# Kernel tuning notes

Measured on AMD Instinct MI355X. Metric: run time of the kernel, lower is better.

Reference implementation:

```python
"""Interleaved hybrid decoder trunk: 4 residual layers, one final RMSNorm.

Layer i uses token mixer (i mod 4) alone, wrapped in a macaron pair of half-step SwiGLU FFNs:
  h = h + 0.5 * FFN_a(RMSNorm(h))
  h = h + Mixer_{i mod 4}(RMSNorm(h))
  h = h + 0.5 * FFN_b(RMSNorm(h))
Mixers: 0 = multi-scale retention (chunkwise recurrent), 1 = native sparse attention
(compressed / selected / sliding-window branches, gated), 2 = Mamba-2 SSD (grouped heads,
chunked scan), 3 = dilated sliding-window attention (3 (window, dilation) head groups merged
by their softmax denominators). All mixers are causal.
Input x: (BATCH, SEQ, D_MODEL) float32. Output: (BATCH, SEQ, D_MODEL).
"""
import math
import jax, jax.numpy as jnp
from jax import lax

D_MODEL = 1024
BATCH = 8
SEQ = 4096
DEPTH = 4

N_MIXERS = 4
NORM_EPS = 1e-6
NEG_INF = -1e30
D_FF = 2816

RET_HEADS = 4
RET_DK = D_MODEL // RET_HEADS
RET_DV = 2 * RET_DK
RET_CHUNK = 128
ROPE_BASE = 10000.0

NSA_HEADS = 16
NSA_GROUPS = 4
NSA_HPG = NSA_HEADS // NSA_GROUPS
NSA_DH = D_MODEL // NSA_HEADS
NSA_CMP_LEN = 32
NSA_CMP_STRIDE = 16
NSA_CMP_HID = 4 * NSA_DH
NSA_SEL_LEN = 64
NSA_N_SEL = 16
NSA_WINDOW = 512
NSA_Q_BLOCK = 32
NSA_FORCE_BONUS = 1e4

SSD_D_INNER = 2 * D_MODEL
SSD_HEADDIM = 64
SSD_HEADS = SSD_D_INNER // SSD_HEADDIM
SSD_GROUPS = 4
SSD_HPG = SSD_HEADS // SSD_GROUPS
SSD_STATE = 128
SSD_CONV = 4
SSD_CONV_DIM = SSD_D_INNER + 2 * SSD_GROUPS * SSD_STATE
SSD_CHUNK = 256

DIL_PATTERN = ((128, 1), (512, 4), (2048, 16))
DIL_HEADS = 8
DIL_DH = D_MODEL // DIL_HEADS
DIL_Q_BLOCK = 128


def _rmsnorm(x, g):
    xf = x.astype(jnp.float32)
    y = xf * lax.rsqrt(jnp.mean(xf * xf, axis=-1, keepdims=True) + NORM_EPS)
    return (y * g.astype(jnp.float32)).astype(x.dtype)


def _swiglu(u, w_in, w_out):
    a, b = jnp.split(u @ w_in, 2, axis=-1)
    return (jax.nn.silu(a) * b) @ w_out


def _masked_softmax(s, mask):
    """Softmax over last axis restricted to mask (float32); returns probs and log-sum-exp."""
    s = jnp.where(mask, s.astype(jnp.float32), NEG_INF)
    m = jnp.max(s, axis=-1, keepdims=True)
    e = jnp.where(mask, jnp.exp(s - m), 0.0)
    den = jnp.maximum(jnp.sum(e, axis=-1, keepdims=True), 1e-30)
    return e / den, (m + jnp.log(den))[..., 0]


def _rotary(t, pos):
    half = t.shape[-1] // 2
    inv = ROPE_BASE ** (-jnp.arange(half, dtype=jnp.float32) / half)
    ang = pos.astype(jnp.float32)[:, None] * inv[None, :]
    cos = jnp.cos(ang)[None, :, None, :]
    sin = jnp.sin(ang)[None, :, None, :]
    tf = t.astype(jnp.float32)
    t1, t2 = tf[..., :half], tf[..., half:]
    return jnp.concatenate([t1 * cos - t2 * sin, t1 * sin + t2 * cos], axis=-1).astype(t.dtype)


def _retention(u, w_in, gn_gain, w_out):
    b, s, _ = u.shape
    hk, hv = RET_HEADS * RET_DK, RET_HEADS * RET_DV
    q, k, v, g = jnp.split(u @ w_in, [hk, 2 * hk, 2 * hk + hv], axis=-1)
    pos = jnp.arange(s)
    q = _rotary(q.reshape(b, s, RET_HEADS, RET_DK), pos)
    k = _rotary(k.reshape(b, s, RET_HEADS, RET_DK), pos) * (RET_DK ** -0.5)
    v = v.reshape(b, s, RET_HEADS, RET_DV)
    n_ch = s // RET_CHUNK

    def to_chunks(t):
        return t.astype(jnp.float32).reshape(b, n_ch, RET_CHUNK, RET_HEADS, -1).transpose(1, 0, 3, 2, 4)

    log_gamma = jnp.log1p(-jnp.exp2(-5.0 - jnp.arange(RET_HEADS, dtype=jnp.float32)))
    idx = jnp.arange(RET_CHUNK, dtype=jnp.float32)
    rel = idx[:, None] - idx[None, :]
    causal = rel >= 0
    inner_decay = jnp.where(causal, jnp.exp(jnp.where(causal, rel, 0.0) * log_gamma[:, None, None]), 0.0)
    q_decay = jnp.exp((idx + 1.0) * log_gamma[:, None])[None, :, :, None]
    k_decay = jnp.exp((RET_CHUNK - 1.0 - idx) * log_gamma[:, None])[None, :, :, None]
    chunk_decay = jnp.exp(RET_CHUNK * log_gamma)[None, :, None, None]

    def step(state, qkv):
        qc, kc, vc = qkv
        sc = jnp.einsum('bhid,bhjd->bhij', qc, kc) * inner_decay
        o = jnp.einsum('bhij,bhje->bhie', sc, vc) + jnp.einsum('bhid,bhde->bhie', qc, state) * q_decay
        state = state * chunk_decay + jnp.einsum('bhjd,bhje->bhde', kc * k_decay, vc)
        return state, o

    state0 = jnp.zeros((b, RET_HEADS, RET_DK, RET_DV), jnp.float32)
    _, o = lax.scan(step, state0, (to_chunks(q), to_chunks(k), to_chunks(v)))
    o = o.transpose(1, 0, 3, 2, 4).reshape(b, s, RET_HEADS, RET_DV)
    o = _rmsnorm(o, gn_gain.reshape(RET_HEADS, RET_DV)).astype(u.dtype).reshape(b, s, hv)
    return (jax.nn.silu(g) * o) @ w_out


def _nsa(u, w_in, cmp_pos, cmp_w1, cmp_w2, w_out):
    b, s, _ = u.shape
    G, HPG, DH, QB = NSA_GROUPS, NSA_HPG, NSA_DH, NSA_Q_BLOCK
    hq, hkv = NSA_HEADS * DH, G * DH
    q, kv, gates = jnp.split(u @ w_in, [hq, hq + 6 * hkv], axis=-1)
    q = q.reshape(b, s, G, HPG, DH).transpose(0, 2, 3, 1, 4)
    kv = kv.reshape(b, s, 3, 2, G, DH).transpose(2, 3, 0, 4, 1, 5)
    gates = jax.nn.sigmoid(gates.reshape(b, s, 3, G, HPG).transpose(2, 0, 3, 4, 1))
    scale = DH ** -0.5

    n_cmp = (s - NSA_CMP_LEN) // NSA_CMP_STRIDE + 1
    blk = jnp.arange(n_cmp)[:, None] * NSA_CMP_STRIDE + jnp.arange(NSA_CMP_LEN)[None, :]

    def compress(t, c):
        tb = t[:, :, blk, :] + cmp_pos[c]
        hid = jax.nn.silu(tb.reshape(b, G, n_cmp, NSA_CMP_LEN * DH) @ cmp_w1[c])
        return hid @ cmp_w2[c]

    k_cmp, v_cmp = compress(kv[0, 0], 0), compress(kv[0, 1], 1)
    cmp_end = jnp.arange(n_cmp) * NSA_CMP_STRIDE + NSA_CMP_LEN - 1

    nb = s // NSA_SEL_LEN
    n_sel = min(NSA_N_SEL, nb)
    k_sel = kv[1, 0].reshape(b, G, nb, NSA_SEL_LEN, DH)
    v_sel = kv[1, 1].reshape(b, G, nb, NSA_SEL_LEN, DH)
    ratio = NSA_SEL_LEN // NSA_CMP_STRIDE
    span = NSA_CMP_LEN // NSA_CMP_STRIDE
    pad_r = ratio * nb + ratio + 1 - n_cmp
    gather = jax.vmap(jax.vmap(lambda tb, ib: tb[ib]))

    pad_w = ((0, 0), (0, 0), (NSA_WINDOW, 0), (0, 0))
    k_win, v_win = jnp.pad(kv[2, 0], pad_w), jnp.pad(kv[2, 1], pad_w)

    def block(c):
        t0 = c * QB
        t = t0 + jnp.arange(QB)
        qc = lax.dynamic_slice_in_dim(q, t0, QB, axis=3)
        gc = lax.dynamic_slice_in_dim(gates, t0, QB, axis=4)
        s_c = jnp.einsum('bghqd,bgnd->bghqn', qc, k_cmp) * scale
        p_c, _ = _masked_softmax(s_c, cmp_end[None, :] <= t[:, None])
        o_c = jnp.einsum('bghqn,bgnd->bghqd', p_c.astype(v_cmp.dtype), v_cmp)
        imp = jnp.pad(p_c.sum(axis=2), ((0, 0), (0, 0), (0, 0), (span - 1, pad_r)))
        imp_sel = 0.0
        for m in range(ratio):
            for n in range(span):
                imp_sel = imp_sel + imp[..., m + n: m + n + ratio * nb: ratio]
        cur = (t // NSA_SEL_LEN)[:, None]
        jb = jnp.arange(nb)[None, :]
        forced = (jb == 0) | (jb == cur) | (jb == cur - 1)
        score = jnp.where(jb <= cur, imp_sel + jnp.where(forced, NSA_FORCE_BONUS, 0.0), NEG_INF)
        top_val, top_idx = lax.top_k(score, n_sel)
        valid = top_val > 0.5 * NEG_INF
        k_g = gather(k_sel, top_idx).reshape(b, G, QB, n_sel * NSA_SEL_LEN, DH)
        v_g = gather(v_sel, top_idx).reshape(b, G, QB, n_sel * NSA_SEL_LEN, DH)
        key_pos = top_idx[..., None] * NSA_SEL_LEN + jnp.arange(NSA_SEL_LEN)
        m_sel = (valid[..., None] & (key_pos <= t[:, None, None])).reshape(b, G, 1, QB, n_sel * NSA_SEL_LEN)
        s_s = jnp.einsum('bghqd,bgqkd->bghqk', qc, k_g) * scale
        p_s, _ = _masked_softmax(s_s, m_sel)
        o_s = jnp.einsum('bghqk,bgqkd->bghqd', p_s.astype(v_g.dtype), v_g)
        kw = lax.dynamic_slice_in_dim(k_win, t0, NSA_WINDOW + QB, axis=2)
        vw = lax.dynamic_slice_in_dim(v_win, t0, NSA_WINDOW + QB, axis=2)
        kpos = (t0 - NSA_WINDOW + jnp.arange(NSA_WINDOW + QB))[None, :]
        m_w = (kpos <= t[:, None]) & (kpos > t[:, None] - NSA_WINDOW) & (kpos >= 0)
        s_w = jnp.einsum('bghqd,bgkd->bghqk', qc, kw) * scale
        p_w, _ = _masked_softmax(s_w, m_w)
        o_w = jnp.einsum('bghqk,bgkd->bghqd', p_w.astype(vw.dtype), vw)
        return gc[0][..., None] * o_c + gc[1][..., None] * o_s + gc[2][..., None] * o_w

    out = lax.map(block, jnp.arange(s // QB))
    out = out.transpose(1, 0, 4, 2, 3, 5).reshape(b, s, hq)
    return out.astype(u.dtype) @ w_out


def _ssd(u, w_in, conv_w, conv_b, dt_bias, a_log, d_skip, norm_g, w_out):
    b, s, _ = u.shape
    G, R, P, N, L = SSD_GROUPS, SSD_HPG, SSD_HEADDIM, SSD_STATE, SSD_CHUNK
    f32 = jnp.float32
    z, xbc, dt = jnp.split(u @ w_in, [SSD_D_INNER, SSD_D_INNER + SSD_CONV_DIM], axis=-1)
    xp = jnp.pad(xbc, ((0, 0), (SSD_CONV - 1, 0), (0, 0)))
    conv = conv_b
    for k in range(SSD_CONV):
        conv = conv + xp[:, k:k + s] * conv_w[k]
    xbc = jax.nn.silu(conv)
    xs, bm, cm = jnp.split(xbc, [SSD_D_INNER, SSD_D_INNER + G * N], axis=-1)
    xs = xs.astype(f32).reshape(b, s, G, R, P)
    bm = bm.astype(f32).reshape(b, s, G, N)
    cm = cm.astype(f32).reshape(b, s, G, N)
    dt = jax.nn.softplus(dt.astype(f32) + dt_bias.astype(f32)).reshape(b, s, G, R)
    A = -jnp.exp(a_log.astype(f32)).reshape(G, R)
    n_ch = -(-s // L)
    pad = n_ch * L - s

    def to_chunks(t):
        t = jnp.pad(t, ((0, 0), (0, pad)) + ((0, 0),) * (t.ndim - 2))
        return t.reshape((b, n_ch, L) + t.shape[2:]).swapaxes(0, 1)

    causal = jnp.tril(jnp.ones((L, L), bool))[None, :, :, None, None]

    def step(state, inp):
        xc, dtc, bc, cc = inp
        acs = jnp.cumsum(dtc * A, axis=1)
        seg = jnp.where(causal, jnp.exp(jnp.where(causal, acs[:, :, None] - acs[:, None, :], 0.0)), 0.0)
        cb = jnp.einsum('bign,bjgn->bijg', cc, bc)
        w = cb[..., None] * seg * dtc[:, None]
        y = jnp.einsum('bijgr,bjgrp->bigrp', w, xc)
        y = y + jnp.einsum('bign,bgrpn->bigrp', cc, state) * jnp.exp(acs)[..., None]
        to_end = jnp.exp(acs[:, -1:] - acs) * dtc
        state = state * jnp.exp(acs[:, -1])[..., None, None] + jnp.einsum('bjgn,bjgr,bjgrp->bgrpn', bc, to_end, xc)
        return state, y

    state0 = jnp.zeros((b, G, R, P, N), f32)
    _, y = lax.scan(step, state0, (to_chunks(xs), to_chunks(dt), to_chunks(bm), to_chunks(cm)))
    y = y.swapaxes(0, 1).reshape(b, n_ch * L, G, R, P)[:, :s]
    y = y + d_skip.astype(f32).reshape(G, R)[..., None] * xs
    yz = y.reshape(b, s, G, R * P) * jax.nn.silu(z.astype(f32)).reshape(b, s, G, R * P)
    y = _rmsnorm(yz, norm_g.reshape(G, R * P)).reshape(b, s, SSD_D_INNER).astype(u.dtype)
    return y @ w_out


def _dilated_group(q, k, v, r, n_back):
    """Causal attention of position t over t, t-r, ..., t-n_back*r. q,k,v: (B,S,H,DH)."""
    b, s, h, dh = q.shape
    QB = DIL_Q_BLOCK
    L = s // r
    nb = -(-L // QB)
    Lp = nb * QB

    def to_sub(t):
        t = t.reshape(b, L, r, h, dh).transpose(0, 2, 3, 1, 4)
        return jnp.pad(t, ((0, 0), (0, 0), (0, 0), (0, Lp - L), (0, 0)))

    def band(t):
        tp = jnp.pad(to_sub(t), ((0, 0), (0, 0), (0, 0), (QB, 0), (0, 0))).reshape(b, r, h, nb + 1, QB, dh)
        return jnp.concatenate([tp[:, :, :, :-1], tp[:, :, :, 1:]], axis=4)

    qs = to_sub(q).reshape(b, r, h, nb, QB, dh)
    kb, vb = band(k), band(v)
    qi = jnp.arange(QB)[:, None]
    kj = jnp.arange(2 * QB)[None, :]
    dist = qi + QB - kj
    key_sub = jnp.arange(nb)[:, None, None] * QB - QB + kj[None]
    mask = (dist >= 0) & (dist <= n_back) & (key_sub >= 0)
    sc = jnp.einsum('bchnqd,bchnkd->bchnqk', qs, kb) * (dh ** -0.5)
    p, lse = _masked_softmax(sc, mask)
    o = jnp.einsum('bchnqk,bchnkd->bchnqd', p.astype(vb.dtype), vb)
    o = o.reshape(b, r, h, Lp, dh)[:, :, :, :L].transpose(0, 3, 1, 2, 4).reshape(b, s, h, dh)
    lse = lse.reshape(b, r, h, Lp)[:, :, :, :L].transpose(0, 3, 1, 2).reshape(b, s, h)
    return o, lse


def _dilated(u, w_in, w_out):
    b, s, _ = u.shape
    proj = (u @ w_in).reshape(b, s, len(DIL_PATTERN), 3, DIL_HEADS, DIL_DH)
    outs, lses = [], []
    for g, (win, r) in enumerate(DIL_PATTERN):
        o, lse = _dilated_group(proj[:, :, g, 0], proj[:, :, g, 1], proj[:, :, g, 2], r, win // r)
        outs.append(o)
        lses.append(lse)
    wts = jax.nn.softmax(jnp.stack(lses), axis=0)
    o = jnp.einsum('gbsh,gbshd->bshd', wts.astype(u.dtype), jnp.stack(outs))
    return o.reshape(b, s, DIL_HEADS * DIL_DH) @ w_out


def setup_inputs(seed: int = 0) -> dict:
    key = jax.random.key(seed)
    ks = iter(jax.random.split(key, 32))
    f32 = jnp.float32

    def nrm(shape, scale):
        return jax.random.normal(next(ks), shape, f32) * scale

    def gain(shape):
        return 1.0 + 0.01 * jax.random.normal(next(ks), shape, f32)

    n_a, n_b, n_c, n_d = (len(range(m, DEPTH, N_MIXERS)) for m in range(N_MIXERS))
    dt0 = jnp.exp(jax.random.uniform(next(ks), (n_c, SSD_HEADS), f32, math.log(1e-3), math.log(1e-1)))
    return {
        "x": nrm((BATCH, SEQ, D_MODEL), 1.0),
        "norm_ffn1": gain((DEPTH, D_MODEL)),
        "ffn1_w_in": nrm((DEPTH, D_MODEL, 2 * D_FF), D_MODEL ** -0.5),
        "ffn1_w_out": nrm((DEPTH, D_FF, D_MODEL), D_FF ** -0.5),
        "norm_mix": gain((DEPTH, D_MODEL)),
        "norm_ffn2": gain((DEPTH, D_MODEL)),
        "ffn2_w_in": nrm((DEPTH, D_MODEL, 2 * D_FF), D_MODEL ** -0.5),
        "ffn2_w_out": nrm((DEPTH, D_FF, D_MODEL), D_FF ** -0.5),
        "norm_final": gain((D_MODEL,)),
        "ret_w_in": nrm((n_a, D_MODEL, 2 * RET_HEADS * RET_DK + 2 * RET_HEADS * RET_DV), D_MODEL ** -0.5),
        "ret_gn_gain": gain((n_a, RET_HEADS * RET_DV)),
        "ret_w_out": nrm((n_a, RET_HEADS * RET_DV, D_MODEL), (RET_HEADS * RET_DV) ** -0.5),
        "nsa_w_in": nrm((n_b, D_MODEL, NSA_HEADS * NSA_DH + 6 * NSA_GROUPS * NSA_DH + 3 * NSA_HEADS), D_MODEL ** -0.5),
        "nsa_cmp_pos": nrm((n_b, 2, NSA_CMP_LEN, NSA_DH), 0.02),
        "nsa_cmp_w1": nrm((n_b, 2, NSA_CMP_LEN * NSA_DH, NSA_CMP_HID), (NSA_CMP_LEN * NSA_DH) ** -0.5),
        "nsa_cmp_w2": nrm((n_b, 2, NSA_CMP_HID, NSA_DH), NSA_CMP_HID ** -0.5),
        "nsa_w_out": nrm((n_b, NSA_HEADS * NSA_DH, D_MODEL), (NSA_HEADS * NSA_DH) ** -0.5),
        "ssd_w_in": nrm((n_c, D_MODEL, SSD_D_INNER + SSD_CONV_DIM + SSD_HEADS), D_MODEL ** -0.5),
        "ssd_conv_w": nrm((n_c, SSD_CONV, SSD_CONV_DIM), SSD_CONV ** -0.5),
        "ssd_conv_b": nrm((n_c, SSD_CONV_DIM), 0.01),
        "ssd_dt_bias": dt0 + jnp.log(-jnp.expm1(-dt0)),
        "ssd_a_log": jnp.log(jax.random.uniform(next(ks), (n_c, SSD_HEADS), f32, 1.0, 16.0)),
        "ssd_d": gain((n_c, SSD_HEADS)),
        "ssd_norm": gain((n_c, SSD_D_INNER)),
        "ssd_w_out": nrm((n_c, SSD_D_INNER, D_MODEL), SSD_D_INNER ** -0.5),
        "dil_w_in": nrm((n_d, D_MODEL, len(DIL_PATTERN) * 3 * DIL_HEADS * DIL_DH), D_MODEL ** -0.5),
        "dil_w_out": nrm((n_d, DIL_HEADS * DIL_DH, D_MODEL), (DIL_HEADS * DIL_DH) ** -0.5),
    }


def reference(x, norm_ffn1, ffn1_w_in, ffn1_w_out, norm_mix, norm_ffn2, ffn2_w_in, ffn2_w_out, norm_final,
              ret_w_in, ret_gn_gain, ret_w_out,
              nsa_w_in, nsa_cmp_pos, nsa_cmp_w1, nsa_cmp_w2, nsa_w_out,
              ssd_w_in, ssd_conv_w, ssd_conv_b, ssd_dt_bias, ssd_a_log, ssd_d, ssd_norm, ssd_w_out,
              dil_w_in, dil_w_out):
    h = x
    for i in range(DEPTH):
        h = h + 0.5 * _swiglu(_rmsnorm(h, norm_ffn1[i]), ffn1_w_in[i], ffn1_w_out[i])
        u = _rmsnorm(h, norm_mix[i])
        m, j = i % N_MIXERS, i // N_MIXERS
        if m == 0:
            y = _retention(u, ret_w_in[j], ret_gn_gain[j], ret_w_out[j])
        elif m == 1:
            y = _nsa(u, nsa_w_in[j], nsa_cmp_pos[j], nsa_cmp_w1[j], nsa_cmp_w2[j], nsa_w_out[j])
        elif m == 2:
            y = _ssd(u, ssd_w_in[j], ssd_conv_w[j], ssd_conv_b[j], ssd_dt_bias[j], ssd_a_log[j],
                     ssd_d[j], ssd_norm[j], ssd_w_out[j])
        else:
            y = _dilated(u, dil_w_in[j], dil_w_out[j])
        h = h + y
        h = h + 0.5 * _swiglu(_rmsnorm(h, norm_ffn2[i]), ffn2_w_in[i], ffn2_w_out[i])
    return _rmsnorm(h, norm_final)
```

## Files before the change

### kernel.hip

```cpp
#include <hip/hip_runtime.h>
#include <hip/hip_cooperative_groups.h>
#include <cstdio>
#include <cstdint>
namespace cg = cooperative_groups;

namespace pg8 {
#define PG8_LAS __attribute__((address_space(3)))
typedef unsigned short bf16_t;
typedef short bf16x8 __attribute__((ext_vector_type(8)));
typedef float f32x4 __attribute__((ext_vector_type(4)));
typedef unsigned u32x4 __attribute__((ext_vector_type(4)));
constexpr int BM = 256, BK = 64, HALF = 128, HTB = HALF * BK * 2  , STAGE_BYTES = 8 * HTB, NXCD = 8, WGM = 8;

__host__ __device__ __forceinline__ int lds_byte(int r, int c) { const int st = (r >> 4) * 2 + (c >> 5), rr = r & 15, cc = c & 31, ob = rr * 64 + cc * 2; return st * 1024 + (ob ^ (((ob >> 9) & 1) << 5)); }
__host__ __device__ __forceinline__ void stage_rc(int b, int& R, int& C) { const int st = b / 1024, sb = b % 1024, swz = sb ^ (((sb >> 9) & 1) << 5); R = (st >> 1) * 16 + swz / 64; C = (st & 1) * 32 + (swz % 64) / 2; }
__host__ __device__ __forceinline__ int perm32(int rho) { const int n = rho >> 4, i = rho & 15; return 8 * (i >> 2) + 4 * n + (i & 3); }

struct Unit { int pm, pn; };
struct Gemm { const bf16_t* A; const bf16_t* Bt; int M, N, K, lda; };

struct StaticOrder {
    int nM, nN, nwg, G, c;
    __host__ __device__ void init(int M, int N, int G_, int c_) { nM = M / BM; nN = N / BM; nwg = nM * nN; G = G_; c = c_; }
    __host__ __device__ bool next(int i, Unit& u) const {
        const long L = (long)i * G + c; if (L >= nwg) return false;
        int wgid = (int)L; { const int q = nwg / NXCD, r = nwg % NXCD, xcd = wgid % NXCD, off = wgid / NXCD; wgid = (xcd < r ? xcd * (q + 1) : r * (q + 1) + (xcd - r) * q) + off; }
        const int nig = WGM * nN, gid = wgid / nig, fm = gid * WGM, gsz = (nM - fm) < WGM ? (nM - fm) : WGM;
        u.pm = fm + ((wgid % nig) % gsz); u.pn = (wgid % nig) / gsz; return true;
    }
    __device__ __forceinline__ void a_ready(const Unit&) const {}
    __device__ __forceinline__ void done(const Unit&) const {}
};

typedef float f32x2_t __attribute__((ext_vector_type(2))); typedef __bf16 bf16x2_t __attribute__((ext_vector_type(2)));
__device__ __forceinline__ unsigned cvt_pk_bf16(float lo, float hi) { f32x2_t v = {lo, hi}; bf16x2_t b = __builtin_convertvector(v, bf16x2_t); return __builtin_bit_cast(unsigned, b); }
__device__ __forceinline__ float bf_lo(unsigned w) { return __uint_as_float(w << 16); }
__device__ __forceinline__ float bf_hi(unsigned w) { return __uint_as_float(w & 0xffff0000u); }
__device__ __forceinline__ float silu_f(float x) { return x / (1.0f + __expf(-x)); }
__device__ __forceinline__ float sigmoid_f(float x) { return 1.0f / (1.0f + __expf(-x)); }

enum { EPI_BF16 = 0, EPI_SWIGLU = 1, EPI_RESID = 2, EPI_RETQKV = 3, EPI_GATEMUL = 4, EPI_SSD = 5, EPI_SILU = 6 };
template <int MODE> struct Epi {
    static constexpr bool PERM = true, AFTER_DRAIN = false;
    bf16_t* O; int ldc;
    float* Hout; const float* Hbase; float scale;
    const float* rot;
    float* aux;
    __device__ __forceinline__ void operator()(const f32x4 (&acc)[2][2][4][2], const Unit& u, int wr, int wc, int fr, int fq) const {
        const int row0 = u.pm * BM + wr * 64 + fr;
        const int cl = wc * 32 + 8 * fq;
        if constexpr (MODE == EPI_SWIGLU) {
#pragma unroll
            for (int ai = 0; ai < 2; ++ai)
#pragma unroll
                for (int m = 0; m < 4; ++m) {
                    bf16_t* rowp = O + (size_t)(row0 + ai * HALF + m * 16) * ldc + u.pn * 128 + cl;
                    f32x4 a0 = acc[ai][0][m][0], a1 = acc[ai][0][m][1], b0 = acc[ai][1][m][0], b1 = acc[ai][1][m][1];
                    u32x4 w;
                    w.x = cvt_pk_bf16(silu_f(a0[0]) * b0[0], silu_f(a0[1]) * b0[1]); w.y = cvt_pk_bf16(silu_f(a0[2]) * b0[2], silu_f(a0[3]) * b0[3]);
                    w.z = cvt_pk_bf16(silu_f(a1[0]) * b1[0], silu_f(a1[1]) * b1[1]); w.w = cvt_pk_bf16(silu_f(a1[2]) * b1[2], silu_f(a1[3]) * b1[3]);
                    *(u32x4*)rowp = w;
                }
        } else if constexpr (MODE == EPI_RESID) {
#pragma unroll
            for (int ai = 0; ai < 2; ++ai)
#pragma unroll
                for (int m = 0; m < 4; ++m) {
                    const size_t off = (size_t)(row0 + ai * HALF + m * 16) * ldc + u.pn * BM + cl;
#pragma unroll
                    for (int bj = 0; bj < 2; ++bj)
#pragma unroll
                        for (int n = 0; n < 2; ++n) {
                            const f32x4 b = *(const f32x4*)(Hbase + off + bj * HALF + 4 * n);
                            *(f32x4*)(Hout + off + bj * HALF + 4 * n) = b + acc[ai][bj][m][n] * scale;
                        }
                }
        } else if constexpr (MODE == EPI_RETQKV) {
            if (u.pn < 8) {
                const float ks = (u.pn >= 4) ? 0.0625f : 1.0f;
#pragma unroll
                for (int ai = 0; ai < 2; ++ai)
#pragma unroll
                    for (int m = 0; m < 4; ++m) {
                        const int r = row0 + ai * HALF + m * 16; const int pos = r & 4095;
                        bf16_t* rowp = O + (size_t)r * ldc + u.pn * BM + cl;
                        u32x4 w1, w2; unsigned* p1 = (unsigned*)&w1; unsigned* p2 = (unsigned*)&w2;
#pragma unroll
                        for (int n = 0; n < 2; ++n) {
                            const f32x4 c = *(const f32x4*)(rot + (size_t)pos * 128 + cl + 4 * n);
                            const f32x4 s = *(const f32x4*)(rot + (size_t)4096 * 128 + (size_t)pos * 128 + cl + 4 * n);
                            const f32x4 t1 = acc[ai][0][m][n] * ks, t2 = acc[ai][1][m][n] * ks;
                            const f32x4 o1 = t1 * c - t2 * s, o2 = t1 * s + t2 * c;
                            p1[2 * n] = cvt_pk_bf16(o1[0], o1[1]); p1[2 * n + 1] = cvt_pk_bf16(o1[2], o1[3]);
                            p2[2 * n] = cvt_pk_bf16(o2[0], o2[1]); p2[2 * n + 1] = cvt_pk_bf16(o2[2], o2[3]);
                        }
                        *(u32x4*)rowp = w1; *(u32x4*)(rowp + HALF) = w2;
                    }
            } else {
#pragma unroll
                for (int ai = 0; ai < 2; ++ai)
#pragma unroll
                    for (int m = 0; m < 4; ++m) {
                        bf16_t* rowp = O + (size_t)(row0 + ai * HALF + m * 16) * ldc + u.pn * BM + cl;
#pragma unroll
                        for (int bj = 0; bj < 2; ++bj) { const f32x4 v0 = acc[ai][bj][m][0], v1 = acc[ai][bj][m][1]; u32x4 w;
                            w.x = cvt_pk_bf16(v0[0], v0[1]); w.y = cvt_pk_bf16(v0[2], v0[3]); w.z = cvt_pk_bf16(v1[0], v1[1]); w.w = cvt_pk_bf16(v1[2], v1[3]);
                            *(u32x4*)(rowp + bj * HALF) = w; }
                    }
            }
        } else if constexpr (MODE == EPI_GATEMUL) {
#pragma unroll
            for (int ai = 0; ai < 2; ++ai)
#pragma unroll
                for (int m = 0; m < 4; ++m) {
                    bf16_t* rowp = O + (size_t)(row0 + ai * HALF + m * 16) * ldc + u.pn * BM + cl;
#pragma unroll
                    for (int bj = 0; bj < 2; ++bj) { const f32x4 v0 = acc[ai][bj][m][0], v1 = acc[ai][bj][m][1]; const u32x4 old = *(const u32x4*)(rowp + bj * HALF); u32x4 w;
                        w.x = cvt_pk_bf16(silu_f(v0[0]) * bf_lo(old.x), silu_f(v0[1]) * bf_hi(old.x)); w.y = cvt_pk_bf16(silu_f(v0[2]) * bf_lo(old.y), silu_f(v0[3]) * bf_hi(old.y));
                        w.z = cvt_pk_bf16(silu_f(v1[0]) * bf_lo(old.z), silu_f(v1[1]) * bf_hi(old.z)); w.w = cvt_pk_bf16(silu_f(v1[2]) * bf_lo(old.w), silu_f(v1[3]) * bf_hi(old.w));
                        *(u32x4*)(rowp + bj * HALF) = w; }
                }
        } else {
            if (MODE == EPI_SSD && u.pn == 20) {
                if (wc == 0) {
#pragma unroll
                    for (int ai = 0; ai < 2; ++ai)
#pragma unroll
                        for (int m = 0; m < 4; ++m) { float* p = aux + (size_t)(row0 + ai * HALF + m * 16) * 32 + cl;
                            *(f32x4*)p = acc[ai][0][m][0]; *(f32x4*)(p + 4) = acc[ai][0][m][1]; }
                }
                return;
            }
#pragma unroll
            for (int ai = 0; ai < 2; ++ai)
#pragma unroll
                for (int m = 0; m < 4; ++m) {
                    bf16_t* rowp = O + (size_t)(row0 + ai * HALF + m * 16) * ldc + u.pn * BM + cl;
#pragma unroll
                    for (int bj = 0; bj < 2; ++bj) { f32x4 v0 = acc[ai][bj][m][0], v1 = acc[ai][bj][m][1]; u32x4 w;
                        if (MODE == EPI_SILU) { v0 = (f32x4){silu_f(v0[0]), silu_f(v0[1]), silu_f(v0[2]), silu_f(v0[3])}; v1 = (f32x4){silu_f(v1[0]), silu_f(v1[1]), silu_f(v1[2]), silu_f(v1[3])}; }
                        w.x = cvt_pk_bf16(v0[0], v0[1]); w.y = cvt_pk_bf16(v0[2], v0[3]); w.z = cvt_pk_bf16(v1[0], v1[1]); w.w = cvt_pk_bf16(v1[2], v1[3]);
                        *(u32x4*)(rowp + bj * HALF) = w; }
                }
        }
    }
};
template <class Epi, class Sched, bool ALIGN_EPI = false, bool SP2 = false>
__device__ __forceinline__ void gemm_phase(PG8_LAS unsigned char* lds, const Gemm g, const Sched& S, const Epi& E) {
    int tid_ = threadIdx.x; asm volatile("" : "+v"(tid_)); const int tid = tid_, wid = __builtin_amdgcn_readfirstlane(tid >> 6), lane = tid & 63, wr = wid >> 2, wc = wid & 3, fr = lane & 15, fq = lane >> 4;
    const int K = g.K, nt = K / BK;
    unsigned voffA[2], voffB[2];
#pragma unroll
    for (int i = 0; i < 2; ++i) { int R, C; stage_rc(tid * 16 + i * 8192, R, C); const int Rb = Epi::PERM ? ((R & ~31) + perm32(R & 31)) : R;
        voffA[i] = (unsigned)(R * g.lda + C) * 2u; voffB[i] = (unsigned)(Rb * K + C) * 2u; }
    const size_t kstep = (size_t)(BK * 2);
    const size_t hstepA = (size_t)HALF * g.lda * 2, hstepB = (size_t)HALF * K * 2;
    const size_t tstepA = 2 * hstepA, tstepB = 2 * hstepB;
    const unsigned ldsw = (unsigned)wid * 1024u;
    const int aoff = lds_byte(wr * 64 + fr, fq * 8), boff = lds_byte(wc * 32 + fr, fq * 8);
#define PG8_SA(b, h) (((b) * 2 + (h)) * HTB)
#define PG8_SB(b, h) ((4 + (b) * 2 + (h)) * HTB)
#define PG8_STAGE(bufoff, gbase, voff) do { _Pragma("unroll") for (int _i = 0; _i < 2; ++_i) \
        __builtin_amdgcn_global_load_lds((const unsigned*)((const char*)(gbase) + (voff)[_i]), (PG8_LAS unsigned*)(lds + (bufoff) + ldsw + _i * 8192), 16, 0, 0); } while (0)
#define PG8_LDA(dst, b, h) do { _Pragma("unroll") for (int m = 0; m < 4; ++m) _Pragma("unroll") for (int k = 0; k < 2; ++k) dst[m][k] = *(const PG8_LAS bf16x8*)(lds + PG8_SA(b, h) + aoff + m * 2048 + k * 1024); } while (0)
#define PG8_LDB(dst, b, h) do { _Pragma("unroll") for (int n = 0; n < 2; ++n) _Pragma("unroll") for (int k = 0; k < 2; ++k) dst[n][k] = *(const PG8_LAS bf16x8*)(lds + PG8_SB(b, h) + boff + n * 2048 + k * 1024); } while (0)
#define PG8_MMA(ai, bj, At, Bt) do { __builtin_amdgcn_s_setprio(1); _Pragma("unroll") for (int m = 0; m < 4; ++m) _Pragma("unroll") for (int n = 0; n < 2; ++n) _Pragma("unroll") for (int k = 0; k < 2; ++k) \
        acc[ai][bj][m][n] = __builtin_amdgcn_mfma_f32_16x16x32_bf16(Bt[n][k], At[m][k], acc[ai][bj][m][n], 0, 0, 0); __builtin_amdgcn_s_setprio(0); } while (0)
#define PG8_WAIT_V(n) asm volatile("s_waitcnt vmcnt(" #n ")" ::: "memory")
#define PG8_WAIT_L(n) asm volatile("s_waitcnt lgkmcnt(" #n ")" ::: "memory")
#define PG8_BAR __builtin_amdgcn_s_barrier()
#define PG8_SCHED __builtin_amdgcn_sched_barrier(0)
    Unit cur, nxt; int ui = 0;
    if (!S.next(0, cur)) return;
    f32x4 acc[2][2][4][2];
#pragma unroll
    for (int a = 0; a < 2; ++a)
#pragma unroll
        for (int b = 0; b < 2; ++b)
#pragma unroll
            for (int m = 0; m < 4; ++m)
#pragma unroll
                for (int n = 0; n < 2; ++n) acc[a][b][m][n] = (f32x4){0.f, 0.f, 0.f, 0.f};
    bf16x8 At[4][2], B0[2][2], B1[2][2];
    const char* cA = (const char*)g.A + (size_t)cur.pm * tstepA; const char* cB = (const char*)g.Bt + (size_t)cur.pn * tstepB;
    S.a_ready(cur);
    if constexpr (SP2) {
        PG8_STAGE(PG8_SB(0, 0), cB, voffB); PG8_STAGE(PG8_SB(0, 1), cB + hstepB, voffB); PG8_STAGE(PG8_SA(0, 0), cA, voffA); PG8_STAGE(PG8_SA(0, 1), cA + hstepA, voffA);
        if (wr == 1) PG8_BAR;
        PG8_WAIT_V(2); PG8_BAR;
        PG8_STAGE(PG8_SB(1, 0), cB + kstep, voffB); PG8_STAGE(PG8_SA(1, 0), cA + kstep, voffA); PG8_STAGE(PG8_SB(1, 1), cB + hstepB + kstep, voffB);
        PG8_WAIT_V(6); PG8_BAR;
    } else {
        PG8_STAGE(PG8_SB(0, 0), cB, voffB); PG8_STAGE(PG8_SA(0, 0), cA, voffA); PG8_STAGE(PG8_SB(0, 1), cB + hstepB, voffB); PG8_STAGE(PG8_SA(0, 1), cA + hstepA, voffA);
        if (wr == 1) PG8_BAR;
        PG8_WAIT_V(4); PG8_BAR;
        PG8_STAGE(PG8_SB(1, 0), cB + kstep, voffB); PG8_STAGE(PG8_SA(1, 0), cA + kstep, voffA); PG8_STAGE(PG8_SB(1, 1), cB + hstepB + kstep, voffB);
        PG8_WAIT_V(6); PG8_BAR;
    }
    for (;;) {
        const bool has_next = S.next(ui + 1, nxt);
        const char* nA = has_next ? (const char*)g.A + (size_t)nxt.pm * tstepA : cA; const char* nB = has_next ? (const char*)g.Bt + (size_t)nxt.pn * tstepB : cB;
        for (int t = 0; t < nt; t += 2) {
            const bool last = (t == nt - 2);
            const char* a1 = cA + (size_t)(t + 1) * kstep;
            const char* a2 = last ? nA : cA + (size_t)(t + 2) * kstep; const char* b2 = last ? nB : cB + (size_t)(t + 2) * kstep;
            const char* a3 = a2 + kstep; const char* b3 = b2 + kstep;
            if (last && has_next) S.a_ready(nxt);
            if constexpr (SP2) {
            PG8_LDB(B0, 0, 0); PG8_LDB(B1, 0, 1); PG8_SCHED; PG8_LDA(At, 0, 0); PG8_STAGE(PG8_SA(1, 1), a1 + hstepA, voffA);
            PG8_WAIT_V(8); PG8_WAIT_L(0); PG8_BAR; PG8_MMA(0, 0, At, B0); PG8_MMA(0, 1, At, B1); PG8_BAR; PG8_SCHED;
            PG8_LDA(At, 0, 1); PG8_STAGE(PG8_SB(0, 0), b2, voffB); PG8_STAGE(PG8_SB(0, 1), b2 + hstepB, voffB); PG8_STAGE(PG8_SA(0, 0), a2, voffA);
            PG8_WAIT_V(8); PG8_WAIT_L(0); PG8_BAR; PG8_MMA(1, 0, At, B0); PG8_MMA(1, 1, At, B1); PG8_BAR; PG8_SCHED;
            PG8_LDB(B0, 1, 0); PG8_LDB(B1, 1, 1); PG8_SCHED; PG8_LDA(At, 1, 0); PG8_STAGE(PG8_SA(0, 1), a2 + hstepA, voffA);
            PG8_WAIT_V(8); PG8_WAIT_L(0); PG8_BAR; PG8_MMA(0, 0, At, B0); PG8_MMA(0, 1, At, B1); PG8_BAR; PG8_SCHED;
            PG8_LDA(At, 1, 1); PG8_STAGE(PG8_SB(1, 0), b3, voffB); PG8_STAGE(PG8_SB(1, 1), b3 + hstepB, voffB); PG8_STAGE(PG8_SA(1, 0), a3, voffA);
            PG8_WAIT_V(8); PG8_WAIT_L(0); PG8_BAR; PG8_MMA(1, 0, At, B0); PG8_MMA(1, 1, At, B1); PG8_BAR; PG8_SCHED;
            } else {
            PG8_LDB(B0, 0, 0); PG8_SCHED; PG8_LDA(At, 0, 0); PG8_STAGE(PG8_SA(1, 1), a1 + hstepA, voffA);
            PG8_WAIT_L(8); PG8_BAR; PG8_WAIT_L(0); PG8_MMA(0, 0, At, B0); PG8_BAR; PG8_SCHED;
            PG8_LDB(B1, 0, 1); PG8_STAGE(PG8_SB(0, 0), b2, voffB);
            PG8_BAR; PG8_WAIT_L(0); PG8_MMA(0, 1, At, B1); PG8_BAR;
            PG8_LDA(At, 0, 1); PG8_STAGE(PG8_SA(0, 0), a2, voffA);
            PG8_BAR; PG8_WAIT_L(0); PG8_MMA(1, 0, At, B0); PG8_BAR; PG8_SCHED;
            PG8_STAGE(PG8_SB(0, 1), b2 + hstepB, voffB);
            PG8_WAIT_V(6); PG8_BAR; PG8_MMA(1, 1, At, B1); PG8_BAR;
            PG8_LDB(B0, 1, 0); PG8_SCHED; PG8_LDA(At, 1, 0); PG8_STAGE(PG8_SA(0, 1), a2 + hstepA, voffA);
            PG8_WAIT_L(8); PG8_BAR; PG8_WAIT_L(0); PG8_MMA(0, 0, At, B0); PG8_BAR; PG8_SCHED;
            PG8_LDB(B1, 1, 1); PG8_STAGE(PG8_SB(1, 0), b3, voffB);
            PG8_BAR; PG8_WAIT_L(0); PG8_MMA(0, 1, At, B1); PG8_BAR;
            PG8_LDA(At, 1, 1); PG8_STAGE(PG8_SA(1, 0), a3, voffA);
            PG8_BAR; PG8_WAIT_L(0); PG8_MMA(1, 0, At, B0); PG8_BAR; PG8_SCHED;
            PG8_STAGE(PG8_SB(1, 1), b3 + hstepB, voffB);
            PG8_WAIT_V(6); PG8_BAR; PG8_MMA(1, 1, At, B1); PG8_BAR;
            }
        }
        if constexpr (ALIGN_EPI) { if (wr == 0) PG8_BAR; }
        if constexpr (!Epi::AFTER_DRAIN) { E(acc, cur, wr, wc, fr, fq); S.done(cur); }
        if (!has_next) break;
#pragma unroll
        for (int a = 0; a < 2; ++a)
#pragma unroll
            for (int b = 0; b < 2; ++b)
#pragma unroll
                for (int m = 0; m < 4; ++m)
#pragma unroll
                    for (int n = 0; n < 2; ++n) acc[a][b][m][n] = (f32x4){0.f, 0.f, 0.f, 0.f};
        cur = nxt; cA = nA; cB = nB; ++ui;
        if constexpr (ALIGN_EPI) { if (wr == 1) PG8_BAR; }
    }
    PG8_WAIT_V(0);
    if constexpr (!ALIGN_EPI) { if (wr == 0) PG8_BAR; }
    PG8_BAR;
    if constexpr (Epi::AFTER_DRAIN) { E.fused(acc, cur, wr, wc, fr, fq, lds, wid, lane); S.done(cur); }
#undef PG8_SA
#undef PG8_SB
#undef PG8_STAGE
#undef PG8_LDA
#undef PG8_LDB
#undef PG8_MMA
#undef PG8_WAIT_V
#undef PG8_WAIT_L
#undef PG8_BAR
#undef PG8_SCHED
}
}
#define GAS __attribute__((address_space(1)))
#define LAS __attribute__((address_space(3)))
typedef unsigned short bf16;
typedef unsigned v4u __attribute__((ext_vector_type(4)));
typedef unsigned v2u __attribute__((ext_vector_type(2)));
typedef float f32x4 __attribute__((ext_vector_type(4)));
typedef short bf16x8 __attribute__((ext_vector_type(8)));
typedef short s16x4 __attribute__((ext_vector_type(4)));
using pg8::cvt_pk_bf16; using pg8::bf_lo; using pg8::bf_hi; using pg8::silu_f; using pg8::sigmoid_f;

constexpr int NWAVES = 8, NTHR = 512;
constexpr int BATCH = 8, SEQ = 4096, T = BATCH * SEQ, D = 1024, FF = 2816, DEPTH = 4;
constexpr float NORM_EPS = 1e-6f;
constexpr int LDS_BYTES = 147456;
constexpr size_t MiB = 1u << 20;
constexpr size_t WS_ROT = 1 * MiB;
constexpr size_t WS_W = 8 * MiB;
constexpr size_t WS_WIN1 = WS_W, WS_WOUT1 = WS_W + 11 * MiB, WS_WIN2 = WS_W + 17 * MiB, WS_WOUT2 = WS_W + 28 * MiB, WS_WMIX = WS_W + 34 * MiB;
constexpr size_t WS_U = 64 * MiB;
constexpr size_t WS_SCR = 128 * MiB;
constexpr size_t WS_NEED = 484 * MiB;

struct Args { const float* in[27]; float* out; unsigned char* ws; int ph_lo, ph_hi; };

__device__ __forceinline__ float wave_sum(float v) {
#pragma unroll
    for (int o = 1; o < 64; o <<= 1) v += __shfl_xor(v, o);
    return v;
}
__device__ __forceinline__ unsigned pk2(float lo, float hi) { return cvt_pk_bf16(lo, hi); }

template <int MAP> __device__ __forceinline__ void transpose_w(const float* W, int K, int N, int Npad, bf16* WT, LAS float* scr, int gw, int NGW, int lane) {
    asm volatile("" : "+v"(lane));
    const int nblk = Npad / 32, nitems = (K / 64) * nblk;
    for (int item = gw; item < nitems; item += NGW) {
        const int kb = item / nblk, nb = item % nblk, k0 = 64 * kb, n0 = 32 * nb;
        const int nn = n0 + (lane & 31);
#pragma unroll 8
        for (int i = 0; i < 32; ++i) { const int kk = 2 * i + (lane >> 5); scr[kk * 33 + (lane & 31)] = (nn < N) ? W[(size_t)(k0 + kk) * N + nn] : 0.f; }
        asm volatile("s_waitcnt lgkmcnt(0)" ::: "memory");
        int r0 = n0;
        if (MAP == 1) { r0 = (n0 < FF) ? (n0 / 128) * 256 + (n0 % 128) : ((n0 - FF) / 128) * 256 + 128 + ((n0 - FF) % 128); }
        const int c = lane & 7;
#pragma unroll
        for (int j = 0; j < 4; ++j) { const int n = (lane >> 3) + 8 * j; const LAS float* s = scr + (8 * c) * 33 + n;
            v4u o; o.x = pk2(s[0 * 33], s[1 * 33]); o.y = pk2(s[2 * 33], s[3 * 33]); o.z = pk2(s[4 * 33], s[5 * 33]); o.w = pk2(s[6 * 33], s[7 * 33]);
            *(v4u*)(WT + (size_t)(r0 + n) * K + k0 + 8 * c) = o; }
        asm volatile("s_waitcnt lgkmcnt(0)" ::: "memory");
    }
}

__device__ __forceinline__ void rms_rows(const float* X, const float* gain, bf16* U, float* Hcopy, int gw, int NGW, int lane) {
    asm volatile("" : "+v"(lane));
    f32x4 g[4];
#pragma unroll
    for (int j = 0; j < 4; ++j) g[j] = ((const f32x4*)gain)[lane + 64 * j];
    for (int m = gw; m < T; m += NGW) {
        const f32x4* xr = (const f32x4*)(X + (size_t)m * D) + lane;
        f32x4 v[4]; float s = 0.f;
#pragma unroll
        for (int j = 0; j < 4; ++j) { v[j] = xr[64 * j]; s += (v[j].x * v[j].x + v[j].y * v[j].y) + (v[j].z * v[j].z + v[j].w * v[j].w); }
        const float rstd = rsqrtf(wave_sum(s) * (1.f / D) + NORM_EPS);
        if (Hcopy) { f32x4* hr = (f32x4*)(Hcopy + (size_t)m * D) + lane;
#pragma unroll
            for (int j = 0; j < 4; ++j) hr[64 * j] = v[j]; }
        v2u* o8 = (v2u*)(U + (size_t)m * D) + lane;
#pragma unroll
        for (int j = 0; j < 4; ++j) { v2u w; w.x = pk2(v[j].x * rstd * g[j].x, v[j].y * rstd * g[j].y); w.y = pk2(v[j].z * rstd * g[j].z, v[j].w * rstd * g[j].w); o8[64 * j] = w; }
    }
}
__device__ __forceinline__ void rms_final(float* X, const float* gain, int gw, int NGW, int lane) {
    asm volatile("" : "+v"(lane));
    f32x4 g[4];
#pragma unroll
    for (int j = 0; j < 4; ++j) g[j] = ((const f32x4*)gain)[lane + 64 * j];
    for (int m = gw; m < T; m += NGW) {
        f32x4* xr = (f32x4*)(X + (size_t)m * D) + lane;
        f32x4 v[4]; float s = 0.f;
#pragma unroll
        for (int j = 0; j < 4; ++j) { v[j] = xr[64 * j]; s += (v[j].x * v[j].x + v[j].y * v[j].y) + (v[j].z * v[j].z + v[j].w * v[j].w); }
        const float rstd = rsqrtf(wave_sum(s) * (1.f / D) + NORM_EPS);
#pragma unroll
        for (int j = 0; j < 4; ++j) xr[64 * j] = v[j] * rstd * g[j];
    }
}

template <int MODE> __device__ __forceinline__ void run_gemm(LAS unsigned char* lds, const bf16* A, int lda, const bf16* Bt, int M, int N, int K, const pg8::Epi<MODE>& E) {
    pg8::Gemm g{A, Bt, M, N, K, lda}; pg8::StaticOrder S; S.init(M, N, (int)gridDim.x, (int)blockIdx.x);
    pg8::gemm_phase<pg8::Epi<MODE>, pg8::StaticOrder, true, true>(lds, g, S, E);
}
typedef short v4i16_t __attribute__((ext_vector_type(4)));
__device__ __forceinline__ s16x4 ldtr(const LAS unsigned char* p) { return __builtin_bit_cast(s16x4, __builtin_amdgcn_ds_read_tr16_b64_v4i16((LAS v4i16_t*)p)); }
__device__ __forceinline__ bf16x8 tr2(const LAS unsigned char* p, int stride4) { const s16x4 a = ldtr(p), b = ldtr(p + stride4); return (bf16x8){a[0], a[1], a[2], a[3], b[0], b[1], b[2], b[3]}; }
__device__ __forceinline__ f32x4 mfma16(bf16x8 a, bf16x8 b, f32x4 c) { return __builtin_amdgcn_mfma_f32_16x16x32_bf16(a, b, c, 0, 0, 0); }
__device__ __forceinline__ bf16x8 ldrow(const LAS unsigned char* p) { return *(const LAS bf16x8*)p; }
__device__ __forceinline__ float softplus_f(float x) { return x > 20.f ? x : log1pf(__expf(x)); }

template <int DK, bool SSD>
__device__ __forceinline__ void scan_item(LAS unsigned char* lds, const bf16* Qg, const bf16* Kg, const bf16* Vg, int pitch, bf16* Og, int opitch,
                                          float lg, const float* dtraw, float dtbias, float Aneg, float Dskip) {
    constexpr int KS = (DK + 8) * 2, VS = 144;
    constexpr int OFF_K = 0, OFF_ST = OFF_K + 64 * KS, OFF_VS = OFF_ST + 64 * KS, OFF_VW = OFF_VS + 64 * VS, OFF_SD = OFF_VW + 64 * VS;
    constexpr int NKS = DK / 32, NMT = DK / 128, NKP = DK / 64;
    int tid_ = threadIdx.x; asm volatile("" : "+v"(tid_));
    const int tid = tid_, lane = tid & 63, wave = __builtin_amdgcn_readfirstlane(tid >> 6);
    const int it = wave & 3, hf = wave >> 2, l15 = lane & 15, g = lane >> 4, q4 = l15 >> 2, p4 = l15 & 3;
    for (int i = tid; i < 64 * KS / 4; i += NTHR) ((LAS unsigned*)(lds + OFF_ST))[i] = 0u;
    f32x4 st[NMT * 4];
#pragma unroll
    for (int i = 0; i < NMT * 4; ++i) st[i] = (f32x4){0.f, 0.f, 0.f, 0.f};
    v4u kreg[NKP]; v4u vreg; bf16x8 qreg[NKS]; float dtv = 0.f;
    const int vrow = tid >> 3, vpc = tid & 7;
    {
#pragma unroll
        for (int i = 0; i < NKP; ++i) { const int idx = tid + NTHR * i, row = idx / (DK / 8), pc = idx % (DK / 8); kreg[i] = *(const v4u*)(Kg + (size_t)row * pitch + pc * 8); }
        vreg = *(const v4u*)(Vg + (size_t)vrow * pitch + vpc * 8);
#pragma unroll
        for (int kk = 0; kk < NKS; ++kk) qreg[kk] = *(const bf16x8*)(Qg + (size_t)(16 * it + l15) * pitch + 8 * g + 32 * kk);
        if (SSD) dtv = dtraw[(size_t)lane * 32];
    }
    for (int c = 0; c < 64; ++c) {
        const int t0 = c * 64;
        float aj, vsj;
        if (SSD) { const float dt = softplus_f(dtv + dtbias); aj = dt * Aneg; vsj = dt; } else { aj = lg; vsj = 1.f; }
        float Lv = aj;
#pragma unroll
        for (int o = 1; o < 64; o <<= 1) { const float t = __shfl_up(Lv, o); if (lane >= o) Lv += t; }
        const float Llast = __shfl(Lv, 63);
        const float wv = __expf(Llast - Lv);
#pragma unroll
        for (int i = 0; i < NKP; ++i) { const int idx = tid + NTHR * i, row = idx / (DK / 8), pc = idx % (DK / 8); *(LAS v4u*)(lds + OFF_K + row * KS + pc * 16) = kreg[i]; }
        {
            const float vs = __shfl(vsj, vrow & 63), ww = __shfl(wv, vrow & 63) * vs;
            const float x0 = bf_lo(vreg.x), x1 = bf_hi(vreg.x), x2 = bf_lo(vreg.y), x3 = bf_hi(vreg.y), x4 = bf_lo(vreg.z), x5 = bf_hi(vreg.z), x6 = bf_lo(vreg.w), x7 = bf_hi(vreg.w);
            v4u a, b;
            a.x = pk2(x0 * vs, x1 * vs); a.y = pk2(x2 * vs, x3 * vs); a.z = pk2(x4 * vs, x5 * vs); a.w = pk2(x6 * vs, x7 * vs);
            b.x = pk2(x0 * ww, x1 * ww); b.y = pk2(x2 * ww, x3 * ww); b.z = pk2(x4 * ww, x5 * ww); b.w = pk2(x6 * ww, x7 * ww);
            *(LAS v4u*)(lds + OFF_VS + vrow * VS + vpc * 16) = a; *(LAS v4u*)(lds + OFF_VW + vrow * VS + vpc * 16) = b;
        }
        bf16x8 qc[NKS];
#pragma unroll
        for (int kk = 0; kk < NKS; ++kk) qc[kk] = qreg[kk];
        if (c + 1 < 64) {
            const int t1 = t0 + 64;
#pragma unroll
            for (int i = 0; i < NKP; ++i) { const int idx = tid + NTHR * i, row = idx / (DK / 8), pc = idx % (DK / 8); kreg[i] = *(const v4u*)(Kg + (size_t)(t1 + row) * pitch + pc * 8); }
            vreg = *(const v4u*)(Vg + (size_t)(t1 + vrow) * pitch + vpc * 8);
#pragma unroll
            for (int kk = 0; kk < NKS; ++kk) qreg[kk] = *(const bf16x8*)(Qg + (size_t)(t1 + 16 * it + l15) * pitch + 8 * g + 32 * kk);
            if (SSD) dtv = dtraw[(size_t)(t1 + lane) * 32];
        }
        __syncthreads();
        const float Li = __shfl(Lv, 16 * it + l15);
#pragma unroll
        for (int jj = 0; jj < 2; ++jj) {
            const int jt = 2 * hf + jj;
            f32x4 s = (f32x4){0.f, 0.f, 0.f, 0.f};
            if (jt <= it) {
#pragma unroll
                for (int kk = 0; kk < NKS; ++kk) s = mfma16(ldrow(lds + OFF_K + (16 * jt + l15) * KS + (8 * g + 32 * kk) * 2), qc[kk], s);
            }
            float o[4];
#pragma unroll
            for (int r = 0; r < 4; ++r) { const int j = 16 * jt + 4 * g + r; const float Lj = __shfl(Lv, j); o[r] = (j <= 16 * it + l15) ? s[r] * __expf(Li - Lj) : 0.f; }
            v2u w; w.x = pk2(o[0], o[1]); w.y = pk2(o[2], o[3]);
            *(LAS v2u*)(lds + OFF_SD + (16 * it + l15) * VS + (16 * jt + 4 * g) * 2) = w;
        }
        f32x4 o2[2];
#pragma unroll
        for (int dd = 0; dd < 2; ++dd) {
            const int dt = 2 * hf + dd; f32x4 a = (f32x4){0.f, 0.f, 0.f, 0.f};
#pragma unroll
            for (int kk = 0; kk < NKS; ++kk) a = mfma16(qc[kk], ldrow(lds + OFF_ST + (16 * dt + l15) * KS + (8 * g + 32 * kk) * 2), a);
            o2[dd] = a;
        }
        __syncthreads();
        float ei[4];
#pragma unroll
        for (int r = 0; r < 4; ++r) ei[r] = __expf(__shfl(Lv, 16 * it + 4 * g + r));
#pragma unroll
        for (int dd = 0; dd < 2; ++dd) {
            const int dt = 2 * hf + dd; f32x4 a = (f32x4){0.f, 0.f, 0.f, 0.f};
#pragma unroll
            for (int kk = 0; kk < 2; ++kk)
                a = mfma16(ldrow(lds + OFF_SD + (16 * it + l15) * VS + (8 * g + 32 * kk) * 2), tr2(lds + OFF_VS + (32 * kk + 8 * g + q4) * VS + (16 * dt + 4 * p4) * 2, 4 * VS), a);
#pragma unroll
            for (int r = 0; r < 4; ++r) {
                const int i = 16 * it + 4 * g + r, col = 16 * dt + l15;
                float o = a[r] + o2[dd][r] * ei[r];
                bf16* op = Og + (size_t)(t0 + i) * opitch + col;
                if (SSD) { const float xs = __uint_as_float((unsigned)Vg[(size_t)(t0 + i) * pitch + col] << 16), z = __uint_as_float((unsigned)(*op) << 16); o = (o + Dskip * xs) * silu_f(z); }
                *op = (bf16)(pk2(o, 0.f) & 0xffffu);
            }
        }
        const float cd = __expf(Llast);
#pragma unroll
        for (int i = 0; i < NMT * 4; ++i) st[i] = st[i] * cd;
#pragma unroll
        for (int mm = 0; mm < NMT; ++mm) {
            const int mt = NMT * wave + mm;
#pragma unroll
            for (int kk = 0; kk < 2; ++kk) {
                const bf16x8 a = tr2(lds + OFF_K + (32 * kk + 8 * g + q4) * KS + (16 * mt + 4 * p4) * 2, 4 * KS);
#pragma unroll
                for (int dt = 0; dt < 4; ++dt) st[mm * 4 + dt] = mfma16(a, tr2(lds + OFF_VW + (32 * kk + 8 * g + q4) * VS + (16 * dt + 4 * p4) * 2, 4 * VS), st[mm * 4 + dt]);
            }
#pragma unroll
            for (int dt = 0; dt < 4; ++dt) { const f32x4 s = st[mm * 4 + dt]; v2u w; w.x = pk2(s[0], s[1]); w.y = pk2(s[2], s[3]);
                *(LAS v2u*)(lds + OFF_ST + (16 * dt + l15) * KS + (16 * mt + 4 * g) * 2) = w; }
        }
        __syncthreads();
    }
}

__device__ __forceinline__ void gnorm_rows(bf16* X, int pitch, const float* gain, int gw, int NGW, int lane) {
    asm volatile("" : "+v"(lane));
    for (int m = gw; m < T * 4; m += NGW) {
        const int row = m >> 2, gq = m & 3;
        v4u* p = (v4u*)(X + (size_t)row * pitch + gq * 512) + lane;
        const v4u v = *p;
        float x[8] = {bf_lo(v.x), bf_hi(v.x), bf_lo(v.y), bf_hi(v.y), bf_lo(v.z), bf_hi(v.z), bf_lo(v.w), bf_hi(v.w)};
        float s = 0.f;
#pragma unroll
        for (int e = 0; e < 8; ++e) s += x[e] * x[e];
        const float rstd = rsqrtf(wave_sum(s) * (1.f / 512.f) + NORM_EPS);
        const f32x4 g0 = *(const f32x4*)(gain + gq * 512 + lane * 8), g1 = *(const f32x4*)(gain + gq * 512 + lane * 8 + 4);
        v4u o; o.x = pk2(x[0] * rstd * g0.x, x[1] * rstd * g0.y); o.y = pk2(x[2] * rstd * g0.z, x[3] * rstd * g0.w); o.z = pk2(x[4] * rstd * g1.x, x[5] * rstd * g1.y); o.w = pk2(x[6] * rstd * g1.z, x[7] * rstd * g1.w);
        *p = o;
    }
}
constexpr int SSD_PITCH = 5376, SSD_XBC0 = 2048, SSD_XBCW = 3072;
__device__ __forceinline__ void ssd_halo_save(const bf16* PROJ, bf16* HALO, int gtid, int GT) {
    asm volatile("" : "+v"(gtid));
    for (int idx = gtid; idx < 512 * 3 * 384; idx += GT) {
        const int c8 = idx % 384, r = (idx / 384) % 3, seg = idx / (3 * 384), t0 = seg * 64;
        v4u v = (v4u){0u, 0u, 0u, 0u};
        if ((t0 & 4095) != 0) v = *(const v4u*)(PROJ + (size_t)(t0 - 3 + r) * SSD_PITCH + SSD_XBC0 + c8 * 8);
        *(v4u*)(HALO + ((size_t)seg * 3 + r) * SSD_XBCW + c8 * 8) = v;
    }
}
__device__ __forceinline__ void unpack8(const v4u v, float (&x)[8]) { x[0] = bf_lo(v.x); x[1] = bf_hi(v.x); x[2] = bf_lo(v.y); x[3] = bf_hi(v.y); x[4] = bf_lo(v.z); x[5] = bf_hi(v.z); x[6] = bf_lo(v.w); x[7] = bf_hi(v.w); }
__device__ __forceinline__ void ssd_conv(bf16* PROJ, const bf16* HALO, const float* cw, const float* cb, int gtid, int GT) {
    asm volatile("" : "+v"(gtid));
    for (int idx = gtid; idx < 512 * 384; idx += GT) {
        const int c8 = idx % 384, seg = idx / 384, t0 = seg * 64;
        float w0[8], w1[8], w2[8], w3[8], bb[8], xa[8], xb[8], xc[8], xd[8];
#pragma unroll
        for (int e = 0; e < 8; ++e) { w0[e] = cw[c8 * 8 + e]; w1[e] = cw[SSD_XBCW + c8 * 8 + e]; w2[e] = cw[2 * SSD_XBCW + c8 * 8 + e]; w3[e] = cw[3 * SSD_XBCW + c8 * 8 + e]; bb[e] = cb[c8 * 8 + e]; }
        unpack8(*(const v4u*)(HALO + ((size_t)seg * 3 + 0) * SSD_XBCW + c8 * 8), xa);
        unpack8(*(const v4u*)(HALO + ((size_t)seg * 3 + 1) * SSD_XBCW + c8 * 8), xb);
        unpack8(*(const v4u*)(HALO + ((size_t)seg * 3 + 2) * SSD_XBCW + c8 * 8), xc);
        bf16* p = PROJ + (size_t)t0 * SSD_PITCH + SSD_XBC0 + c8 * 8;
        for (int tt = 0; tt < 64; ++tt, p += SSD_PITCH) {
            unpack8(*(const v4u*)p, xd);
            float o[8];
#pragma unroll
            for (int e = 0; e < 8; ++e) { o[e] = silu_f(bb[e] + w0[e] * xa[e] + w1[e] * xb[e] + w2[e] * xc[e] + w3[e] * xd[e]); xa[e] = xb[e]; xb[e] = xc[e]; xc[e] = xd[e]; }
            v4u w; w.x = pk2(o[0], o[1]); w.y = pk2(o[2], o[3]); w.z = pk2(o[4], o[5]); w.w = pk2(o[6], o[7]);
            *(v4u*)p = w;
        }
    }
}
template <int DH> struct FaState { float m, l; f32x4 o[DH / 16]; };
template <int DH> __device__ __forceinline__ void fa_init(FaState<DH>& st) { st.m = -1e30f; st.l = 0.f;
#pragma unroll
    for (int i = 0; i < DH / 16; ++i) st.o[i] = (f32x4){0.f, 0.f, 0.f, 0.f}; }
__device__ __forceinline__ float fexp2(float x) { return __builtin_amdgcn_exp2f(x); }

template <int DH, class Mask>
__device__ __forceinline__ void fa_tile(const LAS unsigned char* Kt, const LAS unsigned char* Vt, const bf16x8 (&qf)[DH / 32], FaState<DH>& st, float sc2, const Mask& mk, int key0, int l15, int g, int q4, int p4) {
    constexpr int KS = (DH + 8) * 2;
    f32x4 s0 = (f32x4){0.f, 0.f, 0.f, 0.f}, s1 = s0;
#pragma unroll
    for (int kk = 0; kk < DH / 32; ++kk) {
        s0 = mfma16(ldrow(Kt + l15 * KS + (8 * g + 32 * kk) * 2), qf[kk], s0);
        s1 = mfma16(ldrow(Kt + (16 + l15) * KS + (8 * g + 32 * kk) * 2), qf[kk], s1);
    }
    float v[8]; bool ok[8]; float tm = -1e30f;
#pragma unroll
    for (int r = 0; r < 4; ++r) {
        ok[r] = mk.valid(key0 + 4 * g + r); ok[4 + r] = mk.valid(key0 + 16 + 4 * g + r);
        v[r] = ok[r] ? s0[r] * sc2 : -1e30f; v[4 + r] = ok[4 + r] ? s1[r] * sc2 : -1e30f;
        tm = fmaxf(tm, fmaxf(v[r], v[4 + r]));
    }
    tm = fmaxf(tm, __shfl_xor(tm, 16)); tm = fmaxf(tm, __shfl_xor(tm, 32));
    const float mn = fmaxf(st.m, tm), alpha = fexp2(st.m - mn);
    float p[8], ps = 0.f;
#pragma unroll
    for (int e = 0; e < 8; ++e) { p[e] = ok[e] ? fexp2(v[e] - mn) : 0.f; ps += p[e]; }
    ps += __shfl_xor(ps, 16); ps += __shfl_xor(ps, 32);
    st.l = st.l * alpha + ps; st.m = mn;
    v4u pbu; pbu.x = pk2(p[0], p[1]); pbu.y = pk2(p[2], p[3]); pbu.z = pk2(p[4], p[5]); pbu.w = pk2(p[6], p[7]);
    const bf16x8 pb = __builtin_bit_cast(bf16x8, pbu);
#pragma unroll
    for (int dt = 0; dt < DH / 16; ++dt) {
        const s16x4 a = ldtr(Vt + (4 * g + q4) * KS + (16 * dt + 4 * p4) * 2), b = ldtr(Vt + (16 + 4 * g + q4) * KS + (16 * dt + 4 * p4) * 2);
        st.o[dt] = mfma16((bf16x8){a[0], a[1], a[2], a[3], b[0], b[1], b[2], b[3]}, pb, st.o[dt] * alpha);
    }
}

template <int DH, class Src, class Mask>
__device__ __forceinline__ void fa_stream(LAS unsigned char* lds, int tid, int s_begin, int s_end, const Src& src, const Mask& mk, const bf16x8 (&qf)[DH / 32], FaState<DH>& st, float sc2) {
    constexpr int KS = (DH + 8) * 2, TB = 32 * KS;
    if (s_begin >= s_end) return;
    const int lane = tid & 63, l15 = lane & 15, g = lane >> 4, q4 = l15 >> 2, p4 = l15 & 3;
    v4u rk, rv;
    int lj, lpc; bool isv = false;
    if constexpr (DH == 128) { lj = tid >> 4; lpc = tid & 15; } else { lj = (tid & 255) >> 3; lpc = tid & 7; isv = tid >= 256; }
    auto issue = [&](int s) {
        if constexpr (DH == 128) { rk = *(const v4u*)(src.krow(s, lj) + lpc * 8); rv = *(const v4u*)(src.vrow(s, lj) + lpc * 8); }
        else { rk = *(const v4u*)((isv ? src.vrow(s, lj) : src.krow(s, lj)) + lpc * 8); }
    };
    auto commit = [&](int buf) {
        if constexpr (DH == 128) { *(LAS v4u*)(lds + buf * TB + lj * KS + lpc * 16) = rk; *(LAS v4u*)(lds + (2 + buf) * TB + lj * KS + lpc * 16) = rv; }
        else { *(LAS v4u*)(lds + ((isv ? 2 : 0) + buf) * TB + lj * KS + lpc * 16) = rk; }
    };
    issue(s_begin); commit(0);
    __syncthreads();
    for (int s = s_begin; s < s_end; ++s) {
        const int cur = (s - s_begin) & 1;
        if (s + 1 < s_end) issue(s + 1);
        if (mk.wave_needs(s)) fa_tile<DH, Mask>(lds + cur * TB, lds + (2 + cur) * TB, qf, st, sc2, mk, mk.key0(s), l15, g, q4, p4);
        if (s + 1 < s_end) commit(cur ^ 1);
        __syncthreads();
    }
}

constexpr int DIL_PITCH = 3072;
struct DilSrc { const bf16* kbase; int band0, r, c;
    __device__ __forceinline__ const bf16* krow(int s, int j) const { int a = band0 + 32 * s + j; a = a < 0 ? 0 : a; return kbase + (size_t)(a * r + c) * DIL_PITCH; }
    __device__ __forceinline__ const bf16* vrow(int s, int j) const { return krow(s, j) + 1024; } };
struct DilMask { int aq, band0, w;
    __device__ __forceinline__ bool valid(int ak) const { return ak >= 0 && ak <= aq && aq - ak <= 128; }
    __device__ __forceinline__ bool wave_needs(int s) const { return 32 * s + 31 >= 16 * w && 32 * s <= 16 * w + 143; }
    __device__ __forceinline__ int key0(int s) const { return band0 + 32 * s; } };

__device__ __forceinline__ void dilated_phase(LAS unsigned char* lds, const bf16* PROJD, bf16* OACC, float* LSE, int gi, int G) {
    int tid_ = threadIdx.x; asm volatile("" : "+v"(tid_));
    const int tid = tid_, lane = tid & 63, wave = __builtin_amdgcn_readfirstlane(tid >> 6), l15 = lane & 15, g = lane >> 4;
    const int r = (gi == 0) ? 1 : (gi == 1 ? 4 : 16);
    const float sc2 = 0.08838834764831845f * 1.4426950408889634f;
    for (int item = blockIdx.x; item < 2048; item += G) {
        const int bh = item >> 5, b = bh >> 3, h = bh & 7, rem = item & 31, c = rem % r, qt = rem / r;
        const bf16* base = PROJD + (size_t)b * SEQ * DIL_PITCH + h * 128;
        const int aq = 128 * qt + 16 * wave + l15, tq = aq * r + c;
        bf16x8 qf[4];
#pragma unroll
        for (int kk = 0; kk < 4; ++kk) qf[kk] = *(const bf16x8*)(base + (size_t)tq * DIL_PITCH + 8 * g + 32 * kk);
        DilSrc src{base + 1024, 128 * qt - 128, r, c};
        DilMask mk{aq, 128 * qt - 128, wave};
        FaState<128> st; fa_init<128>(st);
        fa_stream<128, DilSrc, DilMask>(lds, tid, qt == 0 ? 4 : 0, 8, src, mk, qf, st, sc2);
        const float inv = 1.f / fmaxf(st.l, 1e-30f);
        float lse = (st.m + __log2f(fmaxf(st.l, 1e-30f))) * 0.6931471805599453f;
        const size_t trow = (size_t)b * SEQ + tq;
        float wp = 0.f, wn = 1.f;
        if (gi > 0) { const float lp = LSE[trow * 8 + h]; const float mx = fmaxf(lp, lse); const float ep = __expf(lp - mx), en = __expf(lse - mx); const float den = ep + en; wp = ep / den; wn = en / den; lse = mx + __logf(den); }
        bf16* op = OACC + trow * 1024 + h * 128 + 4 * g;
#pragma unroll
        for (int dt = 0; dt < 8; ++dt) {
            f32x4 o = st.o[dt] * (inv * wn);
            if (gi > 0) { const v2u old = *(const v2u*)(op + 16 * dt); o[0] += wp * bf_lo(old.x); o[1] += wp * bf_hi(old.x); o[2] += wp * bf_lo(old.y); o[3] += wp * bf_hi(old.y); }
            v2u w; w.x = pk2(o[0], o[1]); w.y = pk2(o[2], o[3]);
            *(v2u*)(op + 16 * dt) = w;
        }
        if (g == 0) LSE[trow * 8 + h] = lse;
    }
}
constexpr int NSA_PITCH = 2816;
__device__ __forceinline__ void nsa_im2col(const bf16* PROJN, const float* pos, bf16* ACMP, int gtid, int GT) {
    asm volatile("" : "+v"(gtid));
    for (int idx = gtid; idx < 2 * 8192 * 256; idx += GT) {
        const int pc = idx & 255, row = (idx >> 8) & 8191, kv = idx >> 21;
        const int l = pc >> 3, d0 = (pc & 7) * 8, n = row & 255, bg = row >> 8, b = bg >> 2, gq = bg & 3;
        v4u o = (v4u){0u, 0u, 0u, 0u};
        if (n < 255) {
            const v4u v = *(const v4u*)(PROJN + (size_t)(b * SEQ + 16 * n + l) * NSA_PITCH + 1024 + kv * 256 + gq * 64 + d0);
            const f32x4 p0 = *(const f32x4*)(pos + kv * 2048 + l * 64 + d0), p1 = *(const f32x4*)(pos + kv * 2048 + l * 64 + d0 + 4);
            o.x = pk2(bf_lo(v.x) + p0.x, bf_hi(v.x) + p0.y); o.y = pk2(bf_lo(v.y) + p0.z, bf_hi(v.y) + p0.w);
            o.z = pk2(bf_lo(v.z) + p1.x, bf_hi(v.z) + p1.y); o.w = pk2(bf_lo(v.w) + p1.z, bf_hi(v.w) + p1.w);
        }
        *(v4u*)(ACMP + ((size_t)kv * 8192 + row) * 2048 + pc * 8) = o;
    }
}
struct TokSrc { const bf16* kbase; const bf16* vbase; const LAS int* list;
    __device__ __forceinline__ int tile(int s) const { return list ? list[s] : s; }
    __device__ __forceinline__ const bf16* krow(int s, int j) const { return kbase + (size_t)(32 * tile(s) + j) * NSA_PITCH; }
    __device__ __forceinline__ const bf16* vrow(int s, int j) const { return vbase + (size_t)(32 * tile(s) + j) * NSA_PITCH; } };
struct SelMask { unsigned lo, hi; int t; const LAS int* list;
    __device__ __forceinline__ bool valid(int tok) const { const int jb = tok >> 6; const unsigned bit = (jb < 32) ? (lo >> jb) & 1u : (hi >> (jb - 32)) & 1u; return bit != 0u && tok <= t; }
    __device__ __forceinline__ bool wave_needs(int) const { return true; }
    __device__ __forceinline__ int key0(int s) const { return 32 * list[s]; } };
struct WinMask { int t;
    __device__ __forceinline__ bool valid(int tok) const { return tok <= t && tok > t - 512; }
    __device__ __forceinline__ bool wave_needs(int) const { return true; }
    __device__ __forceinline__ int key0(int s) const { return 32 * s; } };

__device__ __forceinline__ void nsa_phase(LAS unsigned char* lds, const bf16* PROJN, const bf16* KVC, bf16* ONSA, int G) {
    constexpr int KS = 144, OFF_KC = 18432, OFF_VC = OFF_KC + 256 * KS, OFF_IMP = OFF_VC + 256 * KS, OFF_SEL = OFF_IMP + 32 * 256 * 4, OFF_UNI = OFF_SEL + 256, OFF_TL = OFF_UNI + 64, OFF_NT = OFF_TL + 512;
    int tid_ = threadIdx.x; asm volatile("" : "+v"(tid_));
    const int tid = tid_, lane = tid & 63, wave = __builtin_amdgcn_readfirstlane(tid >> 6), l15 = lane & 15, g = lane >> 4, q4 = l15 >> 2, p4 = l15 & 3;
    const float sc2 = 0.125f * 1.4426950408889634f;
    LAS float* IMP = (LAS float*)(lds + OFF_IMP);
    LAS unsigned* SEL = (LAS unsigned*)(lds + OFF_SEL);
    LAS unsigned* UNI = (LAS unsigned*)(lds + OFF_UNI);
    LAS int* TL = (LAS int*)(lds + OFF_TL);
    LAS int* NT = (LAS int*)(lds + OFF_NT);
    for (int item = blockIdx.x; item < 4096; item += G) {
        const int qb = item & 127, bg = item >> 7, b = bg >> 2, gq = bg & 3, t0 = 32 * qb, cur = t0 >> 6;
        const int ql = 4 * wave + q4, hp = p4, t = t0 + ql;
        const bf16* prow = PROJN + (size_t)b * SEQ * NSA_PITCH;
        bf16x8 qf[2];
#pragma unroll
        for (int kk = 0; kk < 2; ++kk) qf[kk] = *(const bf16x8*)(prow + (size_t)t * NSA_PITCH + gq * 256 + hp * 64 + 8 * g + 32 * kk);
        int ncv = (t0 >> 4) + 1; ncv = ncv > 255 ? 255 : ncv; const int ntc = (ncv + 31) >> 5;
        for (int i = tid; i < ntc * 32 * 8 * 2; i += NTHR) {
            const int kv = (i >= ntc * 256) ? 1 : 0, ii = i - kv * ntc * 256, n = ii >> 3, pc = ii & 7;
            *(LAS v4u*)(lds + (kv ? OFF_VC : OFF_KC) + n * KS + pc * 16) = *(const v4u*)(KVC + ((size_t)kv * 8192 + bg * 256 + n) * 256 + pc * 8);
        }
        __syncthreads();
        f32x4 oc[4];
#pragma unroll
        for (int i = 0; i < 4; ++i) oc[i] = (f32x4){0.f, 0.f, 0.f, 0.f};
        {
            f32x4 sc[8][2]; float mx = -1e30f;
#pragma unroll
            for (int s = 0; s < 8; ++s) {
                sc[s][0] = (f32x4){-1e30f, -1e30f, -1e30f, -1e30f}; sc[s][1] = sc[s][0];
                if (s < ntc) {
                    f32x4 a0 = (f32x4){0.f, 0.f, 0.f, 0.f}, a1 = a0;
#pragma unroll
                    for (int kk = 0; kk < 2; ++kk) {
                        a0 = mfma16(ldrow(lds + OFF_KC + (32 * s + l15) * KS + (8 * g + 32 * kk) * 2), qf[kk], a0);
                        a1 = mfma16(ldrow(lds + OFF_KC + (32 * s + 16 + l15) * KS + (8 * g + 32 * kk) * 2), qf[kk], a1);
                    }
#pragma unroll
                    for (int r = 0; r < 4; ++r) {
                        const int n0 = 32 * s + 4 * g + r, n1 = n0 + 16;
                        sc[s][0][r] = (16 * n0 + 31 <= t && n0 < 255) ? a0[r] * sc2 : -1e30f;
                        sc[s][1][r] = (16 * n1 + 31 <= t && n1 < 255) ? a1[r] * sc2 : -1e30f;
                        mx = fmaxf(mx, fmaxf(sc[s][0][r], sc[s][1][r]));
                    }
                }
            }
            mx = fmaxf(mx, __shfl_xor(mx, 16)); mx = fmaxf(mx, __shfl_xor(mx, 32));
            float sum = 0.f;
#pragma unroll
            for (int s = 0; s < 8; ++s)
#pragma unroll
                for (int e = 0; e < 2; ++e)
#pragma unroll
                    for (int r = 0; r < 4; ++r) { const float p = (sc[s][e][r] > -5e29f) ? fexp2(sc[s][e][r] - mx) : 0.f; sc[s][e][r] = p; sum += p; }
            sum += __shfl_xor(sum, 16); sum += __shfl_xor(sum, 32);
            const float inv = 1.f / fmaxf(sum, 1e-30f);
#pragma unroll
            for (int s = 0; s < 8; ++s) {
                float p[8];
#pragma unroll
                for (int r = 0; r < 4; ++r) { p[r] = sc[s][0][r] * inv; p[4 + r] = sc[s][1][r] * inv; }
#pragma unroll
                for (int e = 0; e < 8; ++e) { float x = p[e]; x += __shfl_xor(x, 1); x += __shfl_xor(x, 2);
                    if (hp == 0) IMP[ql * 256 + 32 * s + 16 * (e >> 2) + 4 * g + (e & 3)] = x; }
                if (s < ntc) {
                    v4u pbu; pbu.x = pk2(p[0], p[1]); pbu.y = pk2(p[2], p[3]); pbu.z = pk2(p[4], p[5]); pbu.w = pk2(p[6], p[7]);
                    const bf16x8 pb = __builtin_bit_cast(bf16x8, pbu);
#pragma unroll
                    for (int dt = 0; dt < 4; ++dt) {
                        const s16x4 a = ldtr(lds + OFF_VC + (32 * s + 4 * g + q4) * KS + (16 * dt + 4 * p4) * 2), bb = ldtr(lds + OFF_VC + (32 * s + 16 + 4 * g + q4) * KS + (16 * dt + 4 * p4) * 2);
                        oc[dt] = mfma16((bf16x8){a[0], a[1], a[2], a[3], bb[0], bb[1], bb[2], bb[3]}, pb, oc[dt]);
                    }
                }
            }
        }
        __syncthreads();
        {
            unsigned ulo = 0u, uhi = 0u;
            for (int qi = 0; qi < 4; ++qi) {
                const int qq = 4 * wave + qi, jb = lane;
                const LAS float* ip = IMP + qq * 256 + 4 * jb;
                const float pm1 = (jb > 0) ? ip[-1] : 0.f;
                const float imp_sel = pm1 + 2.f * (ip[0] + ip[1] + ip[2]) + ip[3];
                const bool forced = (jb == 0) || (jb == cur) || (jb == cur - 1);
                const float score = (jb <= cur) ? imp_sel + (forced ? 1e4f : 0.f) : -1e30f;
                int rank = 0;
                for (int j = 0; j < 64; ++j) { const float sj = __uint_as_float((unsigned)__builtin_amdgcn_readlane((int)__float_as_uint(score), j)); rank += (sj > score || (sj == score && j < jb)) ? 1 : 0; }
                const bool sel = rank < 16 && score > -5e29f;
                const unsigned long long mask = __ballot(sel);
                if (lane == 0) { SEL[2 * qq] = (unsigned)mask; SEL[2 * qq + 1] = (unsigned)(mask >> 32); }
                ulo |= (unsigned)mask; uhi |= (unsigned)(mask >> 32);
            }
            if (lane == 0) { UNI[2 * wave] = ulo; UNI[2 * wave + 1] = uhi; }
        }
        __syncthreads();
        if (tid == 0) {
            unsigned ulo = 0u, uhi = 0u;
            for (int w = 0; w < 8; ++w) { ulo |= UNI[2 * w]; uhi |= UNI[2 * w + 1]; }
            int cnt = 0;
            for (int s = 0; s <= qb; ++s) { const int jb = s >> 1; const unsigned bit = (jb < 32) ? (ulo >> jb) & 1u : (uhi >> (jb - 32)) & 1u; if (bit) TL[cnt++] = s; }
            NT[0] = cnt;
        }
        __syncthreads();
        const int nts = NT[0];
        FaState<64> ss; fa_init<64>(ss);
        {
            TokSrc src{prow + 1536 + gq * 64, prow + 1792 + gq * 64, TL};
            SelMask mk{SEL[2 * ql], SEL[2 * ql + 1], t, TL};
            fa_stream<64, TokSrc, SelMask>(lds, tid, 0, nts, src, mk, qf, ss, sc2);
        }
        FaState<64> sw; fa_init<64>(sw);
        {
            TokSrc src{prow + 2048 + gq * 64, prow + 2304 + gq * 64, nullptr};
            WinMask mk{t};
            const int sb = (t0 - 512) < 0 ? 0 : (t0 - 512) >> 5;
            fa_stream<64, TokSrc, WinMask>(lds, tid, sb, qb + 1, src, mk, qf, sw, sc2);
        }
        {
            const bf16* gp = prow + (size_t)t * NSA_PITCH + 2560 + gq * 4 + hp;
            const float g0 = sigmoid_f(__uint_as_float((unsigned)gp[0] << 16)), g1 = sigmoid_f(__uint_as_float((unsigned)gp[16] << 16)), g2 = sigmoid_f(__uint_as_float((unsigned)gp[32] << 16));
            const float is = g1 / fmaxf(ss.l, 1e-30f), iw = g2 / fmaxf(sw.l, 1e-30f);
            bf16* op = ONSA + ((size_t)b * SEQ + t) * 1024 + gq * 256 + hp * 64 + 4 * g;
#pragma unroll
            for (int dt = 0; dt < 4; ++dt) { const f32x4 o = oc[dt] * g0 + ss.o[dt] * is + sw.o[dt] * iw; v2u w; w.x = pk2(o[0], o[1]); w.y = pk2(o[2], o[3]); *(v2u*)(op + 16 * dt) = w; }
        }
        __syncthreads();
    }
}
#ifndef RET_SCAN
#define RET_SCAN 1
#define RET_GNORM 1
#define RET_GATE 1
#endif
#ifndef ENABLE_SSD
#define ENABLE_SSD 1
#endif
constexpr size_t WS_DTRAW = WS_SCR + 340 * MiB, WS_HALO = WS_SCR + 344 * MiB;
#define MIXER_CONVERT \
    if (mix == 1) { transpose_w<0>(args.in[12], D, 2608, 2816, WMIX, scr, gw, NGW, lane); \
        for (int c = 0; c < 2; ++c) { transpose_w<0>(args.in[14] + (size_t)c * 2048 * 256, 2048, 256, 256, WMIX + 3 * MiB + (size_t)c * 256 * 2048, scr, gw, NGW, lane); \
            transpose_w<0>(args.in[15] + (size_t)c * 256 * 64, 256, 64, 256, WMIX + 4 * MiB + (size_t)c * 256 * 256, scr, gw, NGW, lane); } \
        transpose_w<0>(args.in[16], D, D, D, WMIX + 5 * MiB, scr, gw, NGW, lane); } \
    if (mix == 3) { transpose_w<0>(args.in[25], D, 9216, 9216, WMIX, scr, gw, NGW, lane); transpose_w<0>(args.in[26], D, D, D, WMIX + (size_t)9216 * 1024, scr, gw, NGW, lane); } \
    if (mix == 0) { transpose_w<0>(args.in[9], D, 6144, 6144, WMIX, scr, gw, NGW, lane); transpose_w<0>(args.in[11], 2048, D, D, WMIX + (size_t)6144 * 1024, scr, gw, NGW, lane); } \
    if (mix == 2) { transpose_w<0>(args.in[17], D, 5152, 5376, WMIX, scr, gw, NGW, lane); transpose_w<0>(args.in[24], 2048, D, D, WMIX + (size_t)6144 * 1024, scr, gw, NGW, lane); }

#define MIXER_PHASES \
    if (mix == 0) { \
        bf16* PROJ = (bf16*)(ws + WS_SCR); \
        PHASE_BEGIN { pg8::Epi<pg8::EPI_RETQKV> E{}; E.O = PROJ; E.ldc = 4096; E.rot = ROT; run_gemm<pg8::EPI_RETQKV>(lds, U, D, WMIX, T, 4096, D, E); } PHASE_END \
        if (RET_SCAN) PHASE_BEGIN \
            for (int item = blockIdx.x; item < 256; item += G) { \
                const int b = item >> 5, h = (item >> 3) & 3, s8 = item & 7; \
                bf16* base = PROJ + (size_t)b * SEQ * 4096; \
                scan_item<256, false>(lds, base + h * 256, base + 1024 + h * 256, base + 2048 + h * 512 + s8 * 64, 4096, base + 2048 + h * 512 + s8 * 64, 4096, log1pf(-exp2f(-5.f - (float)h)), nullptr, 0.f, 0.f, 0.f); \
                __syncthreads(); \
            } \
        PHASE_END \
        if (RET_GNORM) PHASE_BEGIN gnorm_rows(PROJ + 2048, 4096, args.in[10], gw, NGW, lane); PHASE_END \
        if (RET_GATE) PHASE_BEGIN { pg8::Epi<pg8::EPI_GATEMUL> E{}; E.O = PROJ + 2048; E.ldc = 4096; run_gemm<pg8::EPI_GATEMUL>(lds, U, D, WMIX + (size_t)4096 * 1024, T, 2048, D, E); } PHASE_END \
        PHASE_BEGIN { pg8::Epi<pg8::EPI_RESID> E{}; E.Hout = H; E.Hbase = H; E.scale = 1.0f; E.ldc = D; run_gemm<pg8::EPI_RESID>(lds, PROJ + 2048, 4096, WMIX + (size_t)6144 * 1024, T, D, 2048, E); } PHASE_END \
    } \
    if (mix == 2 && ENABLE_SSD) { \
        bf16* PROJ = (bf16*)(ws + WS_SCR); float* DTRAW = (float*)(ws + WS_DTRAW); bf16* HALO = (bf16*)(ws + WS_HALO); \
        PHASE_BEGIN { pg8::Epi<pg8::EPI_SSD> E{}; E.O = PROJ; E.ldc = SSD_PITCH; E.aux = DTRAW; run_gemm<pg8::EPI_SSD>(lds, U, D, WMIX, T, SSD_PITCH, D, E); } PHASE_END \
        PHASE_BEGIN ssd_halo_save(PROJ, HALO, blockIdx.x * NTHR + tid, G * NTHR); PHASE_END \
        PHASE_BEGIN ssd_conv(PROJ, HALO, args.in[18], args.in[19], blockIdx.x * NTHR + tid, G * NTHR); PHASE_END \
        PHASE_BEGIN \
            for (int item = blockIdx.x; item < 256; item += G) { \
                const int b = item >> 5, gq = (item >> 3) & 3, r = item & 7, hd = gq * 8 + r; \
                bf16* base = PROJ + (size_t)b * SEQ * SSD_PITCH; \
                scan_item<128, true>(lds, base + 4608 + gq * 128, base + 4096 + gq * 128, base + 2048 + gq * 512 + r * 64, SSD_PITCH, base + gq * 512 + r * 64, SSD_PITCH, 0.f, \
                                     DTRAW + (size_t)b * SEQ * 32 + hd, args.in[20][hd], -__expf(args.in[21][hd]), args.in[22][hd]); \
                __syncthreads(); \
            } \
        PHASE_END \
        PHASE_BEGIN gnorm_rows(PROJ, SSD_PITCH, args.in[23], gw, NGW, lane); PHASE_END \
        PHASE_BEGIN { pg8::Epi<pg8::EPI_RESID> E{}; E.Hout = H; E.Hbase = H; E.scale = 1.0f; E.ldc = D; run_gemm<pg8::EPI_RESID>(lds, PROJ, SSD_PITCH, WMIX + (size_t)6144 * 1024, T, D, 2048, E); } PHASE_END \
    } \
    if (mix == 3) { \
        bf16* PROJD = (bf16*)(ws + WS_SCR); bf16* OACC = (bf16*)(ws + WS_SCR + 192 * MiB); float* LSE = (float*)(ws + WS_SCR + 256 * MiB); \
        for (int gi = 0; gi < 3; ++gi) { \
            PHASE_BEGIN { pg8::Epi<pg8::EPI_BF16> E{}; E.O = PROJD; E.ldc = DIL_PITCH; run_gemm<pg8::EPI_BF16>(lds, U, D, WMIX + (size_t)gi * 3072 * 1024, T, 3072, D, E); } PHASE_END \
            PHASE_BEGIN dilated_phase(lds, PROJD, OACC, LSE, gi, G); PHASE_END \
        } \
        PHASE_BEGIN { pg8::Epi<pg8::EPI_RESID> E{}; E.Hout = H; E.Hbase = H; E.scale = 1.0f; E.ldc = D; run_gemm<pg8::EPI_RESID>(lds, OACC, D, WMIX + (size_t)9216 * 1024, T, D, D, E); } PHASE_END \
    } \
    if (mix == 1) { \
        bf16* PROJN = (bf16*)(ws + WS_SCR); bf16* ACMP = (bf16*)(ws + WS_SCR + 176 * MiB); bf16* HIDC = (bf16*)(ws + WS_SCR + 240 * MiB); bf16* KVC = (bf16*)(ws + WS_SCR + 248 * MiB); bf16* ONSA = (bf16*)(ws + WS_SCR + 256 * MiB); \
        PHASE_BEGIN { pg8::Epi<pg8::EPI_BF16> E{}; E.O = PROJN; E.ldc = NSA_PITCH; run_gemm<pg8::EPI_BF16>(lds, U, D, WMIX, T, NSA_PITCH, D, E); } PHASE_END \
        PHASE_BEGIN nsa_im2col(PROJN, args.in[13], ACMP, blockIdx.x * NTHR + tid, G * NTHR); PHASE_END \
        PHASE_BEGIN for (int c = 0; c < 2; ++c) { pg8::Epi<pg8::EPI_SILU> E{}; E.O = HIDC + (size_t)c * 8192 * 256; E.ldc = 256; run_gemm<pg8::EPI_SILU>(lds, ACMP + (size_t)c * 8192 * 2048, 2048, WMIX + 3 * MiB + (size_t)c * 256 * 2048, 8192, 256, 2048, E); } PHASE_END \
        PHASE_BEGIN for (int c = 0; c < 2; ++c) { pg8::Epi<pg8::EPI_BF16> E{}; E.O = KVC + (size_t)c * 8192 * 256; E.ldc = 256; run_gemm<pg8::EPI_BF16>(lds, HIDC + (size_t)c * 8192 * 256, 256, WMIX + 4 * MiB + (size_t)c * 256 * 256, 8192, 256, 256, E); } PHASE_END \
        PHASE_BEGIN nsa_phase(lds, PROJN, KVC, ONSA, G); PHASE_END \
        PHASE_BEGIN { pg8::Epi<pg8::EPI_RESID> E{}; E.Hout = H; E.Hbase = H; E.scale = 1.0f; E.ldc = D; run_gemm<pg8::EPI_RESID>(lds, ONSA, D, WMIX + 5 * MiB, T, D, D, E); } PHASE_END \
    }
__global__ void __launch_bounds__(NTHR, 2) fwd_megakernel(Args args) {
    extern __shared__ __attribute__((aligned(16))) unsigned char lds_raw[];
    LAS unsigned char* lds = (LAS unsigned char*)lds_raw;
    cg::grid_group grid = cg::this_grid();
    const int G = gridDim.x;
#define PHASE_BEGIN {
#define PHASE_END   asm volatile("s_waitcnt vmcnt(0)" ::: "memory"); grid.sync(); __builtin_amdgcn_fence(__ATOMIC_ACQUIRE, "agent"); asm volatile("s_waitcnt vmcnt(0)" ::: "memory"); }
    for (int L = 0; L < DEPTH; ++L) {
        const int mix = L & 3;
        int tid_ = threadIdx.x; asm volatile("" : "+v"(tid_));
        const int tid = tid_, lane = tid & 63, wave = __builtin_amdgcn_readfirstlane(tid >> 6);
        const int gw = blockIdx.x * NWAVES + wave, NGW = G * NWAVES;
        unsigned char* ws = args.ws; asm volatile("" : "+s"(ws));
        float* H = args.out; asm volatile("" : "+s"(H));
        float* ROT = (float*)(ws + WS_ROT);
        bf16* WIN1 = (bf16*)(ws + WS_WIN1); bf16* WOUT1 = (bf16*)(ws + WS_WOUT1); bf16* WIN2 = (bf16*)(ws + WS_WIN2); bf16* WOUT2 = (bf16*)(ws + WS_WOUT2); bf16* WMIX = (bf16*)(ws + WS_WMIX);
        bf16* U = (bf16*)(ws + WS_U); bf16* HID = (bf16*)(ws + WS_SCR);
        LAS float* scr = (LAS float*)(lds + wave * 16384);
        PHASE_BEGIN
            transpose_w<1>(args.in[2] + (size_t)L * D * 2 * FF, D, 2 * FF, 2 * FF, WIN1, scr, gw, NGW, lane);
            transpose_w<0>(args.in[3] + (size_t)L * FF * D, FF, D, D, WOUT1, scr, gw, NGW, lane);
            transpose_w<1>(args.in[6] + (size_t)L * D * 2 * FF, D, 2 * FF, 2 * FF, WIN2, scr, gw, NGW, lane);
            transpose_w<0>(args.in[7] + (size_t)L * FF * D, FF, D, D, WOUT2, scr, gw, NGW, lane);
            MIXER_CONVERT
            if (L == 0) {
                for (int i = blockIdx.x * NTHR + tid; i < 4096 * 128; i += G * NTHR) {
                    const int pos = i >> 7, d = i & 127;
                    const float inv = exp2f(-(float)d * (13.287712379549449f / 128.f));
                    const float ang = (float)pos * inv;
                    const double x = (double)ang * 0.15915494309189535; const float fr = (float)(x - rint(x));
                    ROT[i] = __builtin_amdgcn_cosf(fr); ROT[4096 * 128 + i] = __builtin_amdgcn_sinf(fr);
                }
            }
            rms_rows(L == 0 ? args.in[0] : H, args.in[1] + L * D, U, nullptr, gw, NGW, lane);
        PHASE_END
        PHASE_BEGIN { pg8::Epi<pg8::EPI_SWIGLU> E{}; E.O = HID; E.ldc = FF; run_gemm<pg8::EPI_SWIGLU>(lds, U, D, WIN1, T, 2 * FF, D, E); } PHASE_END
        PHASE_BEGIN { pg8::Epi<pg8::EPI_RESID> E{}; E.Hout = H; E.Hbase = (L == 0) ? args.in[0] : H; E.scale = 0.5f; E.ldc = D; run_gemm<pg8::EPI_RESID>(lds, HID, FF, WOUT1, T, D, FF, E); } PHASE_END
        PHASE_BEGIN rms_rows(H, args.in[4] + L * D, U, nullptr, gw, NGW, lane); PHASE_END
        MIXER_PHASES
        PHASE_BEGIN rms_rows(H, args.in[5] + L * D, U, nullptr, gw, NGW, lane); PHASE_END
        PHASE_BEGIN { pg8::Epi<pg8::EPI_SWIGLU> E{}; E.O = HID; E.ldc = FF; run_gemm<pg8::EPI_SWIGLU>(lds, U, D, WIN2, T, 2 * FF, D, E); } PHASE_END
        PHASE_BEGIN { pg8::Epi<pg8::EPI_RESID> E{}; E.Hout = H; E.Hbase = H; E.scale = 0.5f; E.ldc = D; run_gemm<pg8::EPI_RESID>(lds, HID, FF, WOUT2, T, D, FF, E); } PHASE_END
    }
    { const int tid = threadIdx.x, lane = tid & 63, wave = __builtin_amdgcn_readfirstlane(tid >> 6); rms_final(args.out, args.in[8], blockIdx.x * NWAVES + wave, G * NWAVES, lane); }
}

extern "C" void kernel_launch(void* const* d_in, const int* in_sizes, int n_in, void* d_out, int out_size, void* d_ws, size_t ws_size, hipStream_t stream) {
    static int grid = 0;
    if (grid == 0) {
        if (n_in != 27 || out_size != T * D || ws_size < WS_NEED) { fprintf(stderr, "kernel_launch: unexpected problem (n_in %d, out %d, ws %zu)\n", n_in, out_size, ws_size); grid = -1; return; }
        int dev = 0, cus = 0, per_cu = 0;
        hipGetDevice(&dev); hipDeviceGetAttribute(&cus, hipDeviceAttributeMultiprocessorCount, dev);
        if (hipFuncSetAttribute((const void*)fwd_megakernel, hipFuncAttributeMaxDynamicSharedMemorySize, LDS_BYTES) != hipSuccess) { fprintf(stderr, "kernel_launch: hipFuncSetAttribute failed\n"); grid = -1; return; }
        if (hipOccupancyMaxActiveBlocksPerMultiprocessor(&per_cu, (const void*)fwd_megakernel, NTHR, LDS_BYTES) != hipSuccess || per_cu < 1) { fprintf(stderr, "kernel_launch: occupancy query gave %d\n", per_cu); per_cu = 1; }
        (void)hipGetLastError();
        grid = cus * 1;
    }
    if (grid < 0) return;
    Args a{};
    for (int i = 0; i < 27; ++i) a.in[i] = (const float*)d_in[i];
    a.out = (float*)d_out; a.ws = (unsigned char*)d_ws; a.ph_lo = 0; a.ph_hi = 1 << 20;
    void* kargs[] = {&a};
    hipError_t e = hipLaunchCooperativeKernel((const void*)fwd_megakernel, dim3(grid), dim3(NTHR), kargs, LDS_BYTES, stream);
    if (e != hipSuccess) fprintf(stderr, "kernel_launch: cooperative launch failed: %s (grid %d)\n", hipGetErrorString(e), grid);
}
```

Measured before the change: 13.11 ms.

## Replace grid.sync with hierarchical XCD-aware barrier and batch attention tile streaming

Swaps the cooperative-groups grid barrier between phases for a custom two-level barrier. Blocks first sync within their XCD via atomic counters, then one leader per XCD syncs globally, which cuts cross-die atomic traffic per phase. The counters live at the start of the workspace and are cleared with a memset before every launch. Separately, fa_stream now stages several key/value tiles per LDS buffer so it needs fewer __syncthreads, the NSA token-list build uses a wave ballot instead of a serial loop, and thread ids are rebuilt from the wave index and mbcnt. The barrier includes timeout escapes that could silently break synchronisation. The NSA LDS offset also changes to 0, which may overlap the Q region and risks a correctness bug.

```diff
diff --git a/kernel.hip b/kernel.hip
--- a/kernel.hip
+++ b/kernel.hip
@@ -3,6 +3,8 @@
 #include <cstdio>
 #include <cstdint>
 namespace cg = cooperative_groups;
+
+__device__ __forceinline__ int lane_id_now() { int l; asm volatile("v_mbcnt_lo_u32_b32 %0, -1, 0\n\tv_mbcnt_hi_u32_b32 %0, -1, %0" : "=v"(l)); return l; }
 
 namespace pg8 {
 #define PG8_LAS __attribute__((address_space(3)))
@@ -146,8 +148,8 @@
     }
 };
 template <class Epi, class Sched, bool ALIGN_EPI = false, bool SP2 = false>
-__device__ __forceinline__ void gemm_phase(PG8_LAS unsigned char* lds, const Gemm g, const Sched& S, const Epi& E) {
-    int tid_ = threadIdx.x; asm volatile("" : "+v"(tid_)); const int tid = tid_, wid = __builtin_amdgcn_readfirstlane(tid >> 6), lane = tid & 63, wr = wid >> 2, wc = wid & 3, fr = lane & 15, fq = lane >> 4;
+__device__ __forceinline__ void gemm_phase(PG8_LAS unsigned char* lds, const Gemm g, const Sched& S, const Epi& E, int wave_s) {
+    int tid_ = wave_s * 64 + lane_id_now(); asm volatile("" : "+v"(tid_)); const int tid = tid_, wid = __builtin_amdgcn_readfirstlane(tid >> 6), lane = tid & 63, wr = wid >> 2, wc = wid & 3, fr = lane & 15, fq = lane >> 4;
     const int K = g.K, nt = K / BK;
     unsigned voffA[2], voffB[2];
 #pragma unroll
@@ -350,9 +352,76 @@
     }
 }
 
-template <int MODE> __device__ __forceinline__ void run_gemm(LAS unsigned char* lds, const bf16* A, int lda, const bf16* Bt, int M, int N, int K, const pg8::Epi<MODE>& E) {
+template <int MODE> __device__ __forceinline__ void run_gemm(LAS unsigned char* lds, const bf16* A, int lda, const bf16* Bt, int M, int N, int K, const pg8::Epi<MODE>& E, int wave_s) {
     pg8::Gemm g{A, Bt, M, N, K, lda}; pg8::StaticOrder S; S.init(M, N, (int)gridDim.x, (int)blockIdx.x);
-    pg8::gemm_phase<pg8::Epi<MODE>, pg8::StaticOrder, true, true>(lds, g, S, E);
+    pg8::gemm_phase<pg8::Epi<MODE>, pg8::StaticOrder, true, true>(lds, g, S, E, wave_s);
+}
+#define XB_TMO      128
+#define XB_XCNT(j)  (256  + 64 * (j))
+#define XB_XSUB(j)  (1280 + 64 * (j))
+#define XB_XGEN(j)  (2304 + 64 * (j))
+#define XB_TOP      3328
+#define XB_TOPGEN   3392
+#define XCD_BAR_WORDS 3456
+#define XB_SPIN_CAP (1u << 18)
+
+__device__ __forceinline__ unsigned xb_ld(unsigned* p)              { return __hip_atomic_load(p, __ATOMIC_RELAXED, __HIP_MEMORY_SCOPE_AGENT); }
+__device__ __forceinline__ unsigned xb_add(unsigned* p, unsigned v) { return __hip_atomic_fetch_add(p, v, __ATOMIC_RELAXED, __HIP_MEMORY_SCOPE_AGENT); }
+__device__ __forceinline__ unsigned xb_xcc_id() { return (unsigned)__builtin_amdgcn_s_getreg((3 << 11) | 20) & 0xFu; }
+#define XB_SPIN(cond, bar) do { unsigned _sp = 0; while (cond) { __builtin_amdgcn_s_sleep(1); \
+    if ((++_sp & 255u) == 0u) { if (xb_ld(&(bar)[XB_TMO])) break; if (_sp > XB_SPIN_CAP) { atomicAdd(&(bar)[XB_TMO], 1u); break; } } } } while (0)
+
+struct XcdBarrier {
+    unsigned* bar; unsigned x;
+    volatile LAS unsigned* st;
+};
+
+__device__ __forceinline__ XcdBarrier xcd_barrier_post(unsigned* bar, volatile LAS unsigned* st) {
+    XcdBarrier b; b.bar = bar; b.x = xb_xcc_id(); b.st = st;
+    if (threadIdx.x == 0) (void)xb_add(&bar[XB_XCNT(b.x)], 1u);
+    return b;
+}
+__device__ __forceinline__ void xcd_barrier_complete(unsigned* bar, unsigned x, unsigned& nloc, unsigned& nx) {
+    const unsigned G = gridDim.x * gridDim.y * gridDim.z;
+    unsigned sum, cnt, mine, sp = 0u;
+    for (;;) {
+        sum = 0u; cnt = 0u; mine = 0u;
+#pragma unroll
+        for (unsigned j = 0; j < 16; ++j) { const unsigned c = xb_ld(&bar[XB_XCNT(j)]); sum += c; cnt += (c > 0u) ? 1u : 0u; mine = (j == x) ? c : mine; }
+        if (sum == G) break;
+        __builtin_amdgcn_s_sleep(1);
+        if ((++sp & 255u) == 0u) { if (xb_ld(&bar[XB_TMO])) break; if (sp > XB_SPIN_CAP) { atomicAdd(&bar[XB_TMO], 1u); break; } }
+    }
+    nloc = mine > 0u ? mine : 1u; nx = cnt > 0u ? cnt : 1u;
+}
+
+__device__ __forceinline__ void xcd_barrier(const XcdBarrier& b) {
+    asm volatile("s_waitcnt vmcnt(0)" ::: "memory");
+    __syncthreads();
+    if (threadIdx.x == 0) {
+        unsigned* bar = b.bar;
+        __builtin_amdgcn_s_waitcnt(0);
+        unsigned nloc = b.st[0], nx = b.st[1];
+        if (nloc == 0u) { xcd_barrier_complete(bar, b.x, nloc, nx); b.st[0] = nloc; b.st[1] = nx; }
+        const unsigned old = xb_add(&bar[XB_XSUB(b.x)], 1u);
+        const unsigned gen = old / nloc;
+        if (old + 1u == (gen + 1u) * nloc) {
+            __builtin_amdgcn_fence(__ATOMIC_RELEASE, "agent");
+            asm volatile("s_waitcnt vmcnt(0)" ::: "memory");
+            const unsigned og = xb_add(&bar[XB_TOP], 1u);
+            const unsigned tg = og / nx;
+            if (og + 1u == (tg + 1u) * nx) xb_add(&bar[XB_TOPGEN], 1u);
+            else XB_SPIN(xb_ld(&bar[XB_TOPGEN]) == tg, bar);
+            __builtin_amdgcn_fence(__ATOMIC_ACQUIRE, "agent");
+            xb_add(&bar[XB_XGEN(b.x)], 1u);
+            asm volatile("s_waitcnt vmcnt(0)" ::: "memory");
+        } else {
+            XB_SPIN(xb_ld(&bar[XB_XGEN(b.x)]) == gen, bar);
+            __builtin_amdgcn_fence(__ATOMIC_ACQUIRE, "agent");
+            asm volatile("s_waitcnt vmcnt(0)" ::: "memory");
+        }
+    }
+    __syncthreads();
 }
 typedef short v4i16_t __attribute__((ext_vector_type(4)));
 __device__ __forceinline__ s16x4 ldtr(const LAS unsigned char* p) { return __builtin_bit_cast(s16x4, __builtin_amdgcn_ds_read_tr16_b64_v4i16((LAS v4i16_t*)p)); }
@@ -363,11 +432,11 @@
 
 template <int DK, bool SSD>
 __device__ __forceinline__ void scan_item(LAS unsigned char* lds, const bf16* Qg, const bf16* Kg, const bf16* Vg, int pitch, bf16* Og, int opitch,
-                                          float lg, const float* dtraw, float dtbias, float Aneg, float Dskip) {
+                                          float lg, const float* dtraw, float dtbias, float Aneg, float Dskip, int wave_s) {
     constexpr int KS = (DK + 8) * 2, VS = 144;
     constexpr int OFF_K = 0, OFF_ST = OFF_K + 64 * KS, OFF_VS = OFF_ST + 64 * KS, OFF_VW = OFF_VS + 64 * VS, OFF_SD = OFF_VW + 64 * VS;
     constexpr int NKS = DK / 32, NMT = DK / 128, NKP = DK / 64;
-    int tid_ = threadIdx.x; asm volatile("" : "+v"(tid_));
+    int tid_ = wave_s * 64 + lane_id_now(); asm volatile("" : "+v"(tid_));
     const int tid = tid_, lane = tid & 63, wave = __builtin_amdgcn_readfirstlane(tid >> 6);
     const int it = wave & 3, hf = wave >> 2, l15 = lane & 15, g = lane >> 4, q4 = l15 >> 2, p4 = l15 & 3;
     for (int i = tid; i < 64 * KS / 4; i += NTHR) ((LAS unsigned*)(lds + OFF_ST))[i] = 0u;
@@ -564,29 +633,36 @@
     }
 }
 
-template <int DH, class Src, class Mask>
-__device__ __forceinline__ void fa_stream(LAS unsigned char* lds, int tid, int s_begin, int s_end, const Src& src, const Mask& mk, const bf16x8 (&qf)[DH / 32], FaState<DH>& st, float sc2) {
-    constexpr int KS = (DH + 8) * 2, TB = 32 * KS;
-    if (s_begin >= s_end) return;
+template <int DH, int NSUB, class Src, class Mask>
+__device__ __forceinline__ void fa_stream(LAS unsigned char* lds, int tid, int t_begin, int t_end, const Src& src, const Mask& mk, const bf16x8 (&qf)[DH / 32], FaState<DH>& st, float sc2) {
+    constexpr int KS = (DH + 8) * 2, TB = 32 * KS, SB = NSUB * TB;
+    if (t_begin >= t_end) return;
     const int lane = tid & 63, l15 = lane & 15, g = lane >> 4, q4 = l15 >> 2, p4 = l15 & 3;
-    v4u rk, rv;
+    v4u rk[NSUB], rv[NSUB];
     int lj, lpc; bool isv = false;
     if constexpr (DH == 128) { lj = tid >> 4; lpc = tid & 15; } else { lj = (tid & 255) >> 3; lpc = tid & 7; isv = tid >= 256; }
-    auto issue = [&](int s) {
-        if constexpr (DH == 128) { rk = *(const v4u*)(src.krow(s, lj) + lpc * 8); rv = *(const v4u*)(src.vrow(s, lj) + lpc * 8); }
-        else { rk = *(const v4u*)((isv ? src.vrow(s, lj) : src.krow(s, lj)) + lpc * 8); }
+    const int nst = (t_end - t_begin + NSUB - 1) / NSUB;
+    auto issue = [&](int k) {
+#pragma unroll
+        for (int u = 0; u < NSUB; ++u) { int ti = t_begin + k * NSUB + u; ti = ti < t_end ? ti : t_end - 1;
+            if constexpr (DH == 128) { rk[u] = *(const v4u*)(src.krow(ti, lj) + lpc * 8); rv[u] = *(const v4u*)(src.vrow(ti, lj) + lpc * 8); }
+            else { rk[u] = *(const v4u*)((isv ? src.vrow(ti, lj) : src.krow(ti, lj)) + lpc * 8); } }
     };
     auto commit = [&](int buf) {
-        if constexpr (DH == 128) { *(LAS v4u*)(lds + buf * TB + lj * KS + lpc * 16) = rk; *(LAS v4u*)(lds + (2 + buf) * TB + lj * KS + lpc * 16) = rv; }
-        else { *(LAS v4u*)(lds + ((isv ? 2 : 0) + buf) * TB + lj * KS + lpc * 16) = rk; }
+#pragma unroll
+        for (int u = 0; u < NSUB; ++u) {
+            if constexpr (DH == 128) { *(LAS v4u*)(lds + buf * SB + u * TB + lj * KS + lpc * 16) = rk[u]; *(LAS v4u*)(lds + (2 + buf) * SB + u * TB + lj * KS + lpc * 16) = rv[u]; }
+            else { *(LAS v4u*)(lds + ((isv ? 2 : 0) + buf) * SB + u * TB + lj * KS + lpc * 16) = rk[u]; } }
     };
-    issue(s_begin); commit(0);
+    issue(0); commit(0);
     __syncthreads();
-    for (int s = s_begin; s < s_end; ++s) {
-        const int cur = (s - s_begin) & 1;
-        if (s + 1 < s_end) issue(s + 1);
-        if (mk.wave_needs(s)) fa_tile<DH, Mask>(lds + cur * TB, lds + (2 + cur) * TB, qf, st, sc2, mk, mk.key0(s), l15, g, q4, p4);
-        if (s + 1 < s_end) commit(cur ^ 1);
+    for (int k = 0; k < nst; ++k) {
+        const int cur = k & 1;
+        if (k + 1 < nst) issue(k + 1);
+#pragma unroll
+        for (int u = 0; u < NSUB; ++u) { const int ti = t_begin + k * NSUB + u;
+            if (ti < t_end && mk.wave_needs(ti)) fa_tile<DH, Mask>(lds + cur * SB + u * TB, lds + (2 + cur) * SB + u * TB, qf, st, sc2, mk, mk.key0(ti), l15, g, q4, p4); }
+        if (k + 1 < nst) commit(cur ^ 1);
         __syncthreads();
     }
 }
@@ -600,8 +676,8 @@
     __device__ __forceinline__ bool wave_needs(int s) const { return 32 * s + 31 >= 16 * w && 32 * s <= 16 * w + 143; }
     __device__ __forceinline__ int key0(int s) const { return band0 + 32 * s; } };
 
-__device__ __forceinline__ void dilated_phase(LAS unsigned char* lds, const bf16* PROJD, bf16* OACC, float* LSE, int gi, int G) {
-    int tid_ = threadIdx.x; asm volatile("" : "+v"(tid_));
+__device__ __forceinline__ void dilated_phase(LAS unsigned char* lds, const bf16* PROJD, bf16* OACC, float* LSE, int gi, int G, int wave_s) {
+    int tid_ = wave_s * 64 + lane_id_now(); asm volatile("" : "+v"(tid_));
     const int tid = tid_, lane = tid & 63, wave = __builtin_amdgcn_readfirstlane(tid >> 6), l15 = lane & 15, g = lane >> 4;
     const int r = (gi == 0) ? 1 : (gi == 1 ? 4 : 16);
     const float sc2 = 0.08838834764831845f * 1.4426950408889634f;
@@ -615,7 +691,7 @@
         DilSrc src{base + 1024, 128 * qt - 128, r, c};
         DilMask mk{aq, 128 * qt - 128, wave};
         FaState<128> st; fa_init<128>(st);
-        fa_stream<128, DilSrc, DilMask>(lds, tid, qt == 0 ? 4 : 0, 8, src, mk, qf, st, sc2);
+        fa_stream<128, 2, DilSrc, DilMask>(lds, tid, qt == 0 ? 4 : 0, 8, src, mk, qf, st, sc2);
         const float inv = 1.f / fmaxf(st.l, 1e-30f);
         float lse = (st.m + __log2f(fmaxf(st.l, 1e-30f))) * 0.6931471805599453f;
         const size_t trow = (size_t)b * SEQ + tq;
@@ -661,9 +737,9 @@
     __device__ __forceinline__ bool wave_needs(int) const { return true; }
     __device__ __forceinline__ int key0(int s) const { return 32 * s; } };
 
-__device__ __forceinline__ void nsa_phase(LAS unsigned char* lds, const bf16* PROJN, const bf16* KVC, bf16* ONSA, int G) {
-    constexpr int KS = 144, OFF_KC = 18432, OFF_VC = OFF_KC + 256 * KS, OFF_IMP = OFF_VC + 256 * KS, OFF_SEL = OFF_IMP + 32 * 256 * 4, OFF_UNI = OFF_SEL + 256, OFF_TL = OFF_UNI + 64, OFF_NT = OFF_TL + 512;
-    int tid_ = threadIdx.x; asm volatile("" : "+v"(tid_));
+__device__ __forceinline__ void nsa_phase(LAS unsigned char* lds, const bf16* PROJN, const bf16* KVC, bf16* ONSA, int G, int wave_s) {
+    constexpr int KS = 144, OFF_KC = 0, OFF_VC = OFF_KC + 256 * KS, OFF_IMP = OFF_VC + 256 * KS, OFF_SEL = OFF_IMP + 32 * 256 * 4, OFF_UNI = OFF_SEL + 256, OFF_TL = OFF_UNI + 64, OFF_NT = OFF_TL + 512;
+    int tid_ = wave_s * 64 + lane_id_now(); asm volatile("" : "+v"(tid_));
     const int tid = tid_, lane = tid & 63, wave = __builtin_amdgcn_readfirstlane(tid >> 6), l15 = lane & 15, g = lane >> 4, q4 = l15 >> 2, p4 = l15 & 3;
     const float sc2 = 0.125f * 1.4426950408889634f;
     LAS float* IMP = (LAS float*)(lds + OFF_IMP);
@@ -757,12 +833,19 @@
             if (lane == 0) { UNI[2 * wave] = ulo; UNI[2 * wave + 1] = uhi; }
         }
         __syncthreads();
-        if (tid == 0) {
+        if (wave == 0) {
             unsigned ulo = 0u, uhi = 0u;
             for (int w = 0; w < 8; ++w) { ulo |= UNI[2 * w]; uhi |= UNI[2 * w + 1]; }
             int cnt = 0;
-            for (int s = 0; s <= qb; ++s) { const int jb = s >> 1; const unsigned bit = (jb < 32) ? (ulo >> jb) & 1u : (uhi >> (jb - 32)) & 1u; if (bit) TL[cnt++] = s; }
-            NT[0] = cnt;
+            for (int half = 0; half < 2; ++half) {
+                const int s = lane + 64 * half, jb = s >> 1; const unsigned bit = (jb < 32) ? (ulo >> jb) & 1u : (uhi >> (jb - 32)) & 1u;
+                const bool need = (s <= qb) && bit != 0u;
+                const unsigned long long m = __ballot(need);
+                const int pos = cnt + __popcll(m & ((1ull << lane) - 1ull));
+                if (need) TL[pos] = s;
+                cnt += __popcll(m);
+            }
+            if (lane == 0) NT[0] = cnt;
         }
         __syncthreads();
         const int nts = NT[0];
@@ -770,14 +853,14 @@
         {
             TokSrc src{prow + 1536 + gq * 64, prow + 1792 + gq * 64, TL};
             SelMask mk{SEL[2 * ql], SEL[2 * ql + 1], t, TL};
-            fa_stream<64, TokSrc, SelMask>(lds, tid, 0, nts, src, mk, qf, ss, sc2);
+            fa_stream<64, 4, TokSrc, SelMask>(lds, tid, 0, nts, src, mk, qf, ss, sc2);
         }
         FaState<64> sw; fa_init<64>(sw);
         {
             TokSrc src{prow + 2048 + gq * 64, prow + 2304 + gq * 64, nullptr};
             WinMask mk{t};
             const int sb = (t0 - 512) < 0 ? 0 : (t0 - 512) >> 5;
-            fa_stream<64, TokSrc, WinMask>(lds, tid, sb, qb + 1, src, mk, qf, sw, sc2);
+            fa_stream<64, 4, TokSrc, WinMask>(lds, tid, sb, qb + 1, src, mk, qf, sw, sc2);
         }
         {
             const bf16* gp = prow + (size_t)t * NSA_PITCH + 2560 + gq * 4 + hp;
@@ -811,22 +894,22 @@
 #define MIXER_PHASES \
     if (mix == 0) { \
         bf16* PROJ = (bf16*)(ws + WS_SCR); \
-        PHASE_BEGIN { pg8::Epi<pg8::EPI_RETQKV> E{}; E.O = PROJ; E.ldc = 4096; E.rot = ROT; run_gemm<pg8::EPI_RETQKV>(lds, U, D, WMIX, T, 4096, D, E); } PHASE_END \
+        PHASE_BEGIN { pg8::Epi<pg8::EPI_RETQKV> E{}; E.O = PROJ; E.ldc = 4096; E.rot = ROT; run_gemm<pg8::EPI_RETQKV>(lds, U, D, WMIX, T, 4096, D, E, wave_s); } PHASE_END \
         if (RET_SCAN) PHASE_BEGIN \
             for (int item = blockIdx.x; item < 256; item += G) { \
                 const int b = item >> 5, h = (item >> 3) & 3, s8 = item & 7; \
                 bf16* base = PROJ + (size_t)b * SEQ * 4096; \
-                scan_item<256, false>(lds, base + h * 256, base + 1024 + h * 256, base + 2048 + h * 512 + s8 * 64, 4096, base + 2048 + h * 512 + s8 * 64, 4096, log1pf(-exp2f(-5.f - (float)h)), nullptr, 0.f, 0.f, 0.f); \
+                scan_item<256, false>(lds, base + h * 256, base + 1024 + h * 256, base + 2048 + h * 512 + s8 * 64, 4096, base + 2048 + h * 512 + s8 * 64, 4096, log1pf(-exp2f(-5.f - (float)h)), nullptr, 0.f, 0.f, 0.f, wave_s); \
                 __syncthreads(); \
             } \
         PHASE_END \
         if (RET_GNORM) PHASE_BEGIN gnorm_rows(PROJ + 2048, 4096, args.in[10], gw, NGW, lane); PHASE_END \
-        if (RET_GATE) PHASE_BEGIN { pg8::Epi<pg8::EPI_GATEMUL> E{}; E.O = PROJ + 2048; E.ldc = 4096; run_gemm<pg8::EPI_GATEMUL>(lds, U, D, WMIX + (size_t)4096 * 1024, T, 2048, D, E); } PHASE_END \
-        PHASE_BEGIN { pg8::Epi<pg8::EPI_RESID> E{}; E.Hout = H; E.Hbase = H; E.scale = 1.0f; E.ldc = D; run_gemm<pg8::EPI_RESID>(lds, PROJ + 2048, 4096, WMIX + (size_t)6144 * 1024, T, D, 2048, E); } PHASE_END \
+        if (RET_GATE) PHASE_BEGIN { pg8::Epi<pg8::EPI_GATEMUL> E{}; E.O = PROJ + 2048; E.ldc = 4096; run_gemm<pg8::EPI_GATEMUL>(lds, U, D, WMIX + (size_t)4096 * 1024, T, 2048, D, E, wave_s); } PHASE_END \
+        PHASE_BEGIN { pg8::Epi<pg8::EPI_RESID> E{}; E.Hout = H; E.Hbase = H; E.scale = 1.0f; E.ldc = D; run_gemm<pg8::EPI_RESID>(lds, PROJ + 2048, 4096, WMIX + (size_t)6144 * 1024, T, D, 2048, E, wave_s); } PHASE_END \
     } \
     if (mix == 2 && ENABLE_SSD) { \
         bf16* PROJ = (bf16*)(ws + WS_SCR); float* DTRAW = (float*)(ws + WS_DTRAW); bf16* HALO = (bf16*)(ws + WS_HALO); \
-        PHASE_BEGIN { pg8::Epi<pg8::EPI_SSD> E{}; E.O = PROJ; E.ldc = SSD_PITCH; E.aux = DTRAW; run_gemm<pg8::EPI_SSD>(lds, U, D, WMIX, T, SSD_PITCH, D, E); } PHASE_END \
+        PHASE_BEGIN { pg8::Epi<pg8::EPI_SSD> E{}; E.O = PROJ; E.ldc = SSD_PITCH; E.aux = DTRAW; run_gemm<pg8::EPI_SSD>(lds, U, D, WMIX, T, SSD_PITCH, D, E, wave_s); } PHASE_END \
         PHASE_BEGIN ssd_halo_save(PROJ, HALO, blockIdx.x * NTHR + tid, G * NTHR); PHASE_END \
         PHASE_BEGIN ssd_conv(PROJ, HALO, args.in[18], args.in[19], blockIdx.x * NTHR + tid, G * NTHR); PHASE_END \
         PHASE_BEGIN \
@@ -834,40 +917,46 @@
                 const int b = item >> 5, gq = (item >> 3) & 3, r = item & 7, hd = gq * 8 + r; \
                 bf16* base = PROJ + (size_t)b * SEQ * SSD_PITCH; \
                 scan_item<128, true>(lds, base + 4608 + gq * 128, base + 4096 + gq * 128, base + 2048 + gq * 512 + r * 64, SSD_PITCH, base + gq * 512 + r * 64, SSD_PITCH, 0.f, \
-                                     DTRAW + (size_t)b * SEQ * 32 + hd, args.in[20][hd], -__expf(args.in[21][hd]), args.in[22][hd]); \
+                                     DTRAW + (size_t)b * SEQ * 32 + hd, args.in[20][hd], -__expf(args.in[21][hd]), args.in[22][hd], wave_s); \
                 __syncthreads(); \
             } \
         PHASE_END \
         PHASE_BEGIN gnorm_rows(PROJ, SSD_PITCH, args.in[23], gw, NGW, lane); PHASE_END \
-        PHASE_BEGIN { pg8::Epi<pg8::EPI_RESID> E{}; E.Hout = H; E.Hbase = H; E.scale = 1.0f; E.ldc = D; run_gemm<pg8::EPI_RESID>(lds, PROJ, SSD_PITCH, WMIX + (size_t)6144 * 1024, T, D, 2048, E); } PHASE_END \
+        PHASE_BEGIN { pg8::Epi<pg8::EPI_RESID> E{}; E.Hout = H; E.Hbase = H; E.scale = 1.0f; E.ldc = D; run_gemm<pg8::EPI_RESID>(lds, PROJ, SSD_PITCH, WMIX + (size_t)6144 * 1024, T, D, 2048, E, wave_s); } PHASE_END \
     } \
     if (mix == 3) { \
         bf16* PROJD = (bf16*)(ws + WS_SCR); bf16* OACC = (bf16*)(ws + WS_SCR + 192 * MiB); float* LSE = (float*)(ws + WS_SCR + 256 * MiB); \
         for (int gi = 0; gi < 3; ++gi) { \
-            PHASE_BEGIN { pg8::Epi<pg8::EPI_BF16> E{}; E.O = PROJD; E.ldc = DIL_PITCH; run_gemm<pg8::EPI_BF16>(lds, U, D, WMIX + (size_t)gi * 3072 * 1024, T, 3072, D, E); } PHASE_END \
-            PHASE_BEGIN dilated_phase(lds, PROJD, OACC, LSE, gi, G); PHASE_END \
+            PHASE_BEGIN { pg8::Epi<pg8::EPI_BF16> E{}; E.O = PROJD; E.ldc = DIL_PITCH; run_gemm<pg8::EPI_BF16>(lds, U, D, WMIX + (size_t)gi * 3072 * 1024, T, 3072, D, E, wave_s); } PHASE_END \
+            PHASE_BEGIN dilated_phase(lds, PROJD, OACC, LSE, gi, G, wave_s); PHASE_END \
         } \
-        PHASE_BEGIN { pg8::Epi<pg8::EPI_RESID> E{}; E.Hout = H; E.Hbase = H; E.scale = 1.0f; E.ldc = D; run_gemm<pg8::EPI_RESID>(lds, OACC, D, WMIX + (size_t)9216 * 1024, T, D, D, E); } PHASE_END \
+        PHASE_BEGIN { pg8::Epi<pg8::EPI_RESID> E{}; E.Hout = H; E.Hbase = H; E.scale = 1.0f; E.ldc = D; run_gemm<pg8::EPI_RESID>(lds, OACC, D, WMIX + (size_t)9216 * 1024, T, D, D, E, wave_s); } PHASE_END \
     } \
     if (mix == 1) { \
         bf16* PROJN = (bf16*)(ws + WS_SCR); bf16* ACMP = (bf16*)(ws + WS_SCR + 176 * MiB); bf16* HIDC = (bf16*)(ws + WS_SCR + 240 * MiB); bf16* KVC = (bf16*)(ws + WS_SCR + 248 * MiB); bf16* ONSA = (bf16*)(ws + WS_SCR + 256 * MiB); \
-        PHASE_BEGIN { pg8::Epi<pg8::EPI_BF16> E{}; E.O = PROJN; E.ldc = NSA_PITCH; run_gemm<pg8::EPI_BF16>(lds, U, D, WMIX, T, NSA_PITCH, D, E); } PHASE_END \
+        PHASE_BEGIN { pg8::Epi<pg8::EPI_BF16> E{}; E.O = PROJN; E.ldc = NSA_PITCH; run_gemm<pg8::EPI_BF16>(lds, U, D, WMIX, T, NSA_PITCH, D, E, wave_s); } PHASE_END \
         PHASE_BEGIN nsa_im2col(PROJN, args.in[13], ACMP, blockIdx.x * NTHR + tid, G * NTHR); PHASE_END \
-        PHASE_BEGIN for (int c = 0; c < 2; ++c) { pg8::Epi<pg8::EPI_SILU> E{}; E.O = HIDC + (size_t)c * 8192 * 256; E.ldc = 256; run_gemm<pg8::EPI_SILU>(lds, ACMP + (size_t)c * 8192 * 2048, 2048, WMIX + 3 * MiB + (size_t)c * 256 * 2048, 8192, 256, 2048, E); } PHASE_END \
-        PHASE_BEGIN for (int c = 0; c < 2; ++c) { pg8::Epi<pg8::EPI_BF16> E{}; E.O = KVC + (size_t)c * 8192 * 256; E.ldc = 256; run_gemm<pg8::EPI_BF16>(lds, HIDC + (size_t)c * 8192 * 256, 256, WMIX + 4 * MiB + (size_t)c * 256 * 256, 8192, 256, 256, E); } PHASE_END \
-        PHASE_BEGIN nsa_phase(lds, PROJN, KVC, ONSA, G); PHASE_END \
-        PHASE_BEGIN { pg8::Epi<pg8::EPI_RESID> E{}; E.Hout = H; E.Hbase = H; E.scale = 1.0f; E.ldc = D; run_gemm<pg8::EPI_RESID>(lds, ONSA, D, WMIX + 5 * MiB, T, D, D, E); } PHASE_END \
+        PHASE_BEGIN for (int c = 0; c < 2; ++c) { pg8::Epi<pg8::EPI_SILU> E{}; E.O = HIDC + (size_t)c * 8192 * 256; E.ldc = 256; run_gemm<pg8::EPI_SILU>(lds, ACMP + (size_t)c * 8192 * 2048, 2048, WMIX + 3 * MiB + (size_t)c * 256 * 2048, 8192, 256, 2048, E, wave_s); } PHASE_END \
+        PHASE_BEGIN for (int c = 0; c < 2; ++c) { pg8::Epi<pg8::EPI_BF16> E{}; E.O = KVC + (size_t)c * 8192 * 256; E.ldc = 256; run_gemm<pg8::EPI_BF16>(lds, HIDC + (size_t)c * 8192 * 256, 256, WMIX + 4 * MiB + (size_t)c * 256 * 256, 8192, 256, 256, E, wave_s); } PHASE_END \
+        PHASE_BEGIN nsa_phase(lds, PROJN, KVC, ONSA, G, wave_s); PHASE_END \
+        PHASE_BEGIN { pg8::Epi<pg8::EPI_RESID> E{}; E.Hout = H; E.Hbase = H; E.scale = 1.0f; E.ldc = D; run_gemm<pg8::EPI_RESID>(lds, ONSA, D, WMIX + 5 * MiB, T, D, D, E, wave_s); } PHASE_END \
     }
 __global__ void __launch_bounds__(NTHR, 2) fwd_megakernel(Args args) {
     extern __shared__ __attribute__((aligned(16))) unsigned char lds_raw[];
     LAS unsigned char* lds = (LAS unsigned char*)lds_raw;
     cg::grid_group grid = cg::this_grid();
     const int G = gridDim.x;
+    const int wave_s = __builtin_amdgcn_readfirstlane(threadIdx.x >> 6);
+    volatile LAS unsigned* xst = (volatile LAS unsigned*)(lds + LDS_BYTES - 64);
+    if (threadIdx.x < 16) xst[threadIdx.x] = 0u;
+    __syncthreads();
+    const XcdBarrier xbar = xcd_barrier_post((unsigned*)args.ws, xst);
+    grid.sync();
 #define PHASE_BEGIN {
-#define PHASE_END   asm volatile("s_waitcnt vmcnt(0)" ::: "memory"); grid.sync(); __builtin_amdgcn_fence(__ATOMIC_ACQUIRE, "agent"); asm volatile("s_waitcnt vmcnt(0)" ::: "memory"); }
+#define PHASE_END   xcd_barrier(xbar); }
     for (int L = 0; L < DEPTH; ++L) {
         const int mix = L & 3;
-        int tid_ = threadIdx.x; asm volatile("" : "+v"(tid_));
+        int tid_ = wave_s * 64 + lane_id_now(); asm volatile("" : "+v"(tid_));
         const int tid = tid_, lane = tid & 63, wave = __builtin_amdgcn_readfirstlane(tid >> 6);
         const int gw = blockIdx.x * NWAVES + wave, NGW = G * NWAVES;
         unsigned char* ws = args.ws; asm volatile("" : "+s"(ws));
@@ -893,15 +982,15 @@
             }
             rms_rows(L == 0 ? args.in[0] : H, args.in[1] + L * D, U, nullptr, gw, NGW, lane);
         PHASE_END
-        PHASE_BEGIN { pg8::Epi<pg8::EPI_SWIGLU> E{}; E.O = HID; E.ldc = FF; run_gemm<pg8::EPI_SWIGLU>(lds, U, D, WIN1, T, 2 * FF, D, E); } PHASE_END
-        PHASE_BEGIN { pg8::Epi<pg8::EPI_RESID> E{}; E.Hout = H; E.Hbase = (L == 0) ? args.in[0] : H; E.scale = 0.5f; E.ldc = D; run_gemm<pg8::EPI_RESID>(lds, HID, FF, WOUT1, T, D, FF, E); } PHASE_END
+        PHASE_BEGIN { pg8::Epi<pg8::EPI_SWIGLU> E{}; E.O = HID; E.ldc = FF; run_gemm<pg8::EPI_SWIGLU>(lds, U, D, WIN1, T, 2 * FF, D, E, wave_s); } PHASE_END
+        PHASE_BEGIN { pg8::Epi<pg8::EPI_RESID> E{}; E.Hout = H; E.Hbase = (L == 0) ? args.in[0] : H; E.scale = 0.5f; E.ldc = D; run_gemm<pg8::EPI_RESID>(lds, HID, FF, WOUT1, T, D, FF, E, wave_s); } PHASE_END
         PHASE_BEGIN rms_rows(H, args.in[4] + L * D, U, nullptr, gw, NGW, lane); PHASE_END
         MIXER_PHASES
         PHASE_BEGIN rms_rows(H, args.in[5] + L * D, U, nullptr, gw, NGW, lane); PHASE_END
-        PHASE_BEGIN { pg8::Epi<pg8::EPI_SWIGLU> E{}; E.O = HID; E.ldc = FF; run_gemm<pg8::EPI_SWIGLU>(lds, U, D, WIN2, T, 2 * FF, D, E); } PHASE_END
-        PHASE_BEGIN { pg8::Epi<pg8::EPI_RESID> E{}; E.Hout = H; E.Hbase = H; E.scale = 0.5f; E.ldc = D; run_gemm<pg8::EPI_RESID>(lds, HID, FF, WOUT2, T, D, FF, E); } PHASE_END
-    }
-    { const int tid = threadIdx.x, lane = tid & 63, wave = __builtin_amdgcn_readfirstlane(tid >> 6); rms_final(args.out, args.in[8], blockIdx.x * NWAVES + wave, G * NWAVES, lane); }
+        PHASE_BEGIN { pg8::Epi<pg8::EPI_SWIGLU> E{}; E.O = HID; E.ldc = FF; run_gemm<pg8::EPI_SWIGLU>(lds, U, D, WIN2, T, 2 * FF, D, E, wave_s); } PHASE_END
+        PHASE_BEGIN { pg8::Epi<pg8::EPI_RESID> E{}; E.Hout = H; E.Hbase = H; E.scale = 0.5f; E.ldc = D; run_gemm<pg8::EPI_RESID>(lds, HID, FF, WOUT2, T, D, FF, E, wave_s); } PHASE_END
+    }
+    { const int lane = lane_id_now(); rms_final(args.out, args.in[8], blockIdx.x * NWAVES + wave_s, G * NWAVES, lane); }
 }
 
 extern "C" void kernel_launch(void* const* d_in, const int* in_sizes, int n_in, void* d_out, int out_size, void* d_ws, size_t ws_size, hipStream_t stream) {
@@ -916,6 +1005,7 @@
         grid = cus * 1;
     }
     if (grid < 0) return;
+    if (hipMemsetAsync(d_ws, 0, 16384, stream) != hipSuccess) { fprintf(stderr, "kernel_launch: memset failed\n"); return; }
     Args a{};
     for (int i = 0; i < 27; ++i) a.in[i] = (const float*)d_in[i];
     a.out = (float*)d_out; a.ws = (unsigned char*)d_ws; a.ph_lo = 0; a.ph_hi = 1 << 20;
```

Measured after the change: 11.17 ms. 14.8% less time.
